# Performance work log

Measured on AMD Instinct MI355X. Metric: run time of the kernel, lower is better.

## Reference

```python
"""One inference step of one layer of a hybrid streaming encoder. The layer runs two parallel token mixers, RWKV-7 time mixing and Mamba-2 SSD, and merges them with sigmoid gates. It is wrapped in a macaron pair of half-step SwiGLU FFNs, uses DeepNorm post-LayerNorm, and is preceded by 16 Hymba-style meta tokens.

The layer computes, per token:
  x <- LN1(ALPHA*x + 0.5*SwiGLU1(x))
  p  = x @ w_in        (one combined projection; columns = [RWKV r,k,v,decay-lora,aaa-lora,gate-lora | SSM z, xBC, dt | gates])
  yA = RWKV7(token-shift(p_rw))  -> @ w_rw_out
  yB = Mamba2-SSD(conv(xBC), z, dt) -> @ w_ssm_out
  x <- LN2(ALPHA*x + (sig(gA)*yA + sig(gB)*yB) @ w_out)
  x <- LN3(ALPHA*x + 0.5*SwiGLU2(x))

Inputs:
  x_prompt  (BATCH, SEQ, D_MODEL)
  x_sample  (DEC_BATCH, DEC_SEQ, D_MODEL)
  state_rwkv_shift (DEPTH, DEC_BATCH, 1, RW_SHIFT_COLS)                 previous token's projected RWKV columns
  state_wkv        (DEPTH, DEC_BATCH, RW_HEADS, RW_HEAD, RW_HEAD)       RWKV-7 matrix state [value, key]
  state_conv       (DEPTH, DEC_BATCH, CONV_W-1, CONV_DIM)               last 3 pre-conv xBC rows
  state_ssm        (DEPTH, DEC_BATCH, SSM_HEADS, SSM_HEAD, SSM_STATE)   SSD state
  then the weights (leading DEPTH axis) and meta_tokens (N_META, D_MODEL).

Returns the tuple
  (y_prompt (BATCH,SEQ,D_MODEL), y_sample (DEC_BATCH,DEC_SEQ,D_MODEL),
   p_shift (DEPTH,BATCH,1,RW_SHIFT_COLS), p_wkv (DEPTH,BATCH,RW_HEADS,RW_HEAD,RW_HEAD),
   p_conv (DEPTH,BATCH,CONV_W-1,CONV_DIM), p_ssm (DEPTH,BATCH,SSM_HEADS,SSM_HEAD,SSM_STATE),
   s_shift, s_wkv, s_conv, s_ssm  (same layouts with DEC_BATCH)).
"""
import math
import jax, jax.numpy as jnp
from jax import lax

D_MODEL = 2048
BATCH = 4
SEQ = 2048
DEPTH = 1
DEC_BATCH = 16
DEC_SEQ = 16

CHUNK = 64
N_META = 16
PROMPT_PAD = (-N_META) % CHUNK
RW_HEAD = 64
RW_DIM = D_MODEL // 2
RW_HEADS = RW_DIM // RW_HEAD
RW_DECAY_LORA = 96
RW_AAA_LORA = 96
RW_GATE_LORA = 256
RW_SHIFT_COLS = 3 * RW_DIM + RW_DECAY_LORA + RW_AAA_LORA + RW_GATE_LORA
RW_SPLITS = (RW_DIM, 2 * RW_DIM, 3 * RW_DIM, 3 * RW_DIM + RW_DECAY_LORA, 3 * RW_DIM + RW_DECAY_LORA + RW_AAA_LORA)
RW_GN_EPS = 64e-5
SSM_HEAD = 64
SSM_DIM = D_MODEL
SSM_HEADS = SSM_DIM // SSM_HEAD
SSM_GROUPS = 4
SSM_HPG = SSM_HEADS // SSM_GROUPS
SSM_STATE = 128
CONV_W = 4
CONV_DIM = SSM_DIM + 2 * SSM_GROUPS * SSM_STATE
RMS_EPS = 1e-5
N_IN = RW_SHIFT_COLS + SSM_DIM + CONV_DIM + SSM_HEADS + 2 * D_MODEL
IN_SPLITS = (RW_SHIFT_COLS, RW_SHIFT_COLS + SSM_DIM, RW_SHIFT_COLS + SSM_DIM + CONV_DIM, RW_SHIFT_COLS + SSM_DIM + CONV_DIM + SSM_HEADS)
D_FF = 5632
LN_EPS = 1e-5
ALPHA = (2 * DEPTH) ** 0.25
BETA = (8 * DEPTH) ** -0.25


def layer_norm(x, g, b):
    xf = x.astype(jnp.float32)
    mu = jnp.mean(xf, axis=-1, keepdims=True)
    var = jnp.mean(jnp.square(xf - mu), axis=-1, keepdims=True)
    return ((xf - mu) * lax.rsqrt(var + LN_EPS) * g + b).astype(x.dtype)


def swiglu(x, w_gu, w_dn):
    g, u = jnp.split(x @ w_gu, 2, axis=-1)
    return (jax.nn.silu(g) * u) @ w_dn


def token_shift(p, hist, mu):
    prev = jnp.concatenate([hist.astype(p.dtype), p[:, :-1]], axis=1)
    return p + (prev - p) * mu, p[:, -1:]


def causal_dwconv(u, hist, w, b):
    l = u.shape[1]
    full = jnp.concatenate([hist.astype(u.dtype), u], axis=1)
    out = b + sum(full[:, i:i + l] * w[i] for i in range(CONV_W))
    return out, full[:, l:]


def rwkv7_mix(p_rw, shift_hist, wkv0, rw_mu, rw_w0, rw_w2, rw_a0, rw_a2, rw_g2, rw_kk, rw_ka, rw_rk, rw_gn_w, rw_gn_b):
    f32 = jnp.float32
    ps, new_shift = token_shift(p_rw, shift_hist, rw_mu)
    r, k, v, wd, ad, gd = jnp.split(ps, RW_SPLITS, axis=-1)
    b, l = r.shape[:2]
    w_log = -jax.nn.softplus(-(rw_w0 + jnp.tanh(wd) @ rw_w2).astype(f32)) - 0.5
    decay = jnp.exp(-jnp.exp(w_log))
    a = jax.nn.sigmoid((rw_a0 + ad @ rw_a2).astype(f32))
    g = jax.nn.sigmoid(gd) @ rw_g2
    hd = lambda t: t.reshape(b, l, RW_HEADS, RW_HEAD).astype(f32)
    r, k, v, decay, a = hd(r), hd(k), hd(v), hd(decay), hd(a)
    kk = k * rw_kk
    kk = kk / jnp.maximum(jnp.linalg.norm(kk, axis=-1, keepdims=True), 1e-12)
    k = k * (1.0 + (a - 1.0) * rw_ka)

    def step(S, inp):
        r_t, w_t, k_t, v_t, kk_t, a_t = inp
        sa = jnp.einsum('bhvk,bhk->bhv', S, -kk_t)
        S = S * w_t[:, :, None, :] + sa[..., None] * (kk_t * a_t)[:, :, None, :] + v_t[..., None] * k_t[:, :, None, :]
        return S, jnp.einsum('bhvk,bhk->bhv', S, r_t)

    tm = lambda t: jnp.moveaxis(t, 1, 0)
    wkv_t, y = lax.scan(step, wkv0.astype(f32), (tm(r), tm(decay), tm(k), tm(v), tm(kk), tm(a)))
    y = jnp.moveaxis(y, 0, 1)
    mu = jnp.mean(y, axis=-1, keepdims=True)
    var = jnp.mean(jnp.square(y - mu), axis=-1, keepdims=True)
    yn = ((y - mu) * lax.rsqrt(var + RW_GN_EPS)).reshape(b, l, RW_DIM) * rw_gn_w + rw_gn_b
    bonus = (jnp.sum(r * k * rw_rk, axis=-1, keepdims=True) * v).reshape(b, l, RW_DIM)
    out = ((yn + bonus) * g).astype(p_rw.dtype)
    return out, new_shift, wkv_t.astype(wkv0.dtype)


def ssd_scan(x, dt, a, bm, cm, h0, chunk):
    b, l = x.shape[:2]
    nc = l // chunk
    x = x.reshape(b, nc, chunk, SSM_GROUPS, SSM_HPG, SSM_HEAD)
    dt = dt.reshape(b, nc, chunk, SSM_GROUPS, SSM_HPG)
    bm = bm.reshape(b, nc, chunk, SSM_GROUPS, SSM_STATE)
    cm = cm.reshape(b, nc, chunk, SSM_GROUPS, SSM_STATE)
    acs = jnp.cumsum(dt * a.reshape(SSM_GROUPS, SSM_HPG), axis=2)
    xdt = x * dt[..., None]
    causal = jnp.tril(jnp.ones((chunk, chunk), dtype=bool))[:, :, None, None]
    seg = acs[:, :, :, None] - acs[:, :, None, :]
    lmat = jnp.exp(jnp.where(causal, seg, -jnp.inf))
    cb = jnp.einsum('bcign,bcjgn->bcijg', cm, bm)
    y_diag = jnp.einsum('bcijgh,bcjghp->bcighp', cb[..., None] * lmat, xdt)
    to_end = jnp.exp(acs[:, :, -1:] - acs)
    states = jnp.einsum('bcjgn,bcjghp->bcghpn', bm, xdt * to_end[..., None])
    chunk_decay = jnp.exp(acs[:, :, -1])

    def carry(h, inp):
        st, dec = inp
        return h * dec[..., None, None] + st, h

    h0g = h0.reshape(b, SSM_GROUPS, SSM_HPG, SSM_HEAD, SSM_STATE)
    h_t, h_in = lax.scan(carry, h0g, (jnp.moveaxis(states, 1, 0), jnp.moveaxis(chunk_decay, 1, 0)))
    h_in = jnp.moveaxis(h_in, 0, 1)
    y_off = jnp.einsum('bcign,bcghpn->bcighp', cm, h_in) * jnp.exp(acs)[..., None]
    y = (y_diag + y_off).reshape(b, l, SSM_HEADS, SSM_HEAD)
    return y, h_t.reshape(b, SSM_HEADS, SSM_HEAD, SSM_STATE)


def mamba2_mix(p_z, p_xbc, p_dt, conv_hist, ssm0, pad, chunk, conv_w, conv_b, dt_bias, a_log, d_skip, ssm_norm_w):
    f32 = jnp.float32
    xbc, new_conv = causal_dwconv(p_xbc, conv_hist, conv_w, conv_b)
    xbc = jax.nn.silu(xbc)
    xs, bm, cm = jnp.split(xbc, (SSM_DIM, SSM_DIM + SSM_GROUPS * SSM_STATE), axis=-1)
    b, l = xs.shape[:2]
    dt = jax.nn.softplus((p_dt + dt_bias).astype(f32))
    a = -jnp.exp(a_log.astype(f32))
    xh = xs.reshape(b, l, SSM_HEADS, SSM_HEAD).astype(f32)
    bm = bm.reshape(b, l, SSM_GROUPS, SSM_STATE).astype(f32)
    cm = cm.reshape(b, l, SSM_GROUPS, SSM_STATE).astype(f32)
    padf = lambda t: jnp.pad(t, ((0, 0), (pad, 0)) + ((0, 0),) * (t.ndim - 2))
    y, ssm_t = ssd_scan(padf(xh), padf(dt), a, padf(bm), padf(cm), ssm0.astype(f32), chunk)
    y = y[:, pad:] + xh * d_skip[:, None]
    y = y.reshape(b, l, SSM_DIM) * jax.nn.silu(p_z.astype(f32))
    yg = y.reshape(b, l, SSM_GROUPS, SSM_DIM // SSM_GROUPS)
    yg = yg * lax.rsqrt(jnp.mean(jnp.square(yg), axis=-1, keepdims=True) + RMS_EPS)
    out = (yg.reshape(b, l, SSM_DIM) * ssm_norm_w).astype(p_z.dtype)
    return out, new_conv, ssm_t.astype(ssm0.dtype)


def trunk_layer(x, shift_hist, wkv0, conv_hist, ssm0, pad, chunk, lw):
    x = layer_norm(ALPHA * x + 0.5 * swiglu(x, lw['ffn1_gu'], lw['ffn1_dn']), lw['ln1_g'], lw['ln1_b'])
    proj = x @ lw['w_in']
    p_rw, p_z, p_xbc, p_dt, p_gate = jnp.split(proj, IN_SPLITS, axis=-1)
    y_rw, new_shift, wkv_t = rwkv7_mix(p_rw, shift_hist, wkv0, lw['rw_mu'], lw['rw_w0'], lw['rw_w2'], lw['rw_a0'], lw['rw_a2'], lw['rw_g2'], lw['rw_kk'], lw['rw_ka'], lw['rw_rk'], lw['rw_gn_w'], lw['rw_gn_b'])
    y_ssm, new_conv, ssm_t = mamba2_mix(p_z, p_xbc, p_dt, conv_hist, ssm0, pad, chunk, lw['conv_w'], lw['conv_b'], lw['dt_bias'], lw['a_log'], lw['d_skip'], lw['ssm_norm_w'])
    g_a, g_b = jnp.split(jax.nn.sigmoid(p_gate + lw['b_gate']), 2, axis=-1)
    merged = g_a * (y_rw @ lw['w_rw_out']) + g_b * (y_ssm @ lw['w_ssm_out'])
    x = layer_norm(ALPHA * x + merged @ lw['w_out'], lw['ln2_g'], lw['ln2_b'])
    x = layer_norm(ALPHA * x + 0.5 * swiglu(x, lw['ffn2_gu'], lw['ffn2_dn']), lw['ln3_g'], lw['ln3_b'])
    return x, new_shift, wkv_t, new_conv, ssm_t


def setup_inputs(seed: int = 0) -> dict:
    key = jax.random.key(seed)
    ks = iter(jax.random.split(key, 64))

    def nrm(shape, scale):
        return jax.random.normal(next(ks), shape, jnp.float32) * scale

    def unif(shape, lo, hi):
        return jax.random.uniform(next(ks), shape, jnp.float32, lo, hi)

    L = DEPTH
    dt0 = jnp.exp(unif((L, SSM_HEADS), math.log(1e-3), math.log(1e-1)))
    return {
        'x_prompt': nrm((BATCH, SEQ, D_MODEL), 1.0),
        'x_sample': nrm((DEC_BATCH, DEC_SEQ, D_MODEL), 1.0),
        'state_rwkv_shift': nrm((L, DEC_BATCH, 1, RW_SHIFT_COLS), 1.0),
        'state_wkv': nrm((L, DEC_BATCH, RW_HEADS, RW_HEAD, RW_HEAD), 0.3),
        'state_conv': nrm((L, DEC_BATCH, CONV_W - 1, CONV_DIM), 1.0),
        'state_ssm': nrm((L, DEC_BATCH, SSM_HEADS, SSM_HEAD, SSM_STATE), 0.1),
        'meta_tokens': nrm((N_META, D_MODEL), 1.0),
        'ffn1_gu': nrm((L, D_MODEL, 2 * D_FF), D_MODEL ** -0.5),
        'ffn1_dn': nrm((L, D_FF, D_MODEL), BETA * D_FF ** -0.5),
        'ln1_g': 1.0 + nrm((L, D_MODEL), 0.02),
        'ln1_b': nrm((L, D_MODEL), 0.02),
        'w_in': nrm((L, D_MODEL, N_IN), D_MODEL ** -0.5),
        'b_gate': nrm((L, 2 * D_MODEL), 0.1),
        'rw_mu': unif((L, RW_SHIFT_COLS), 0.0, 1.0),
        'rw_w0': unif((L, RW_DIM), -6.0, -1.0),
        'rw_w2': nrm((L, RW_DECAY_LORA, RW_DIM), 0.1 * RW_DECAY_LORA ** -0.5),
        'rw_a0': nrm((L, RW_DIM), 0.1),
        'rw_a2': nrm((L, RW_AAA_LORA, RW_DIM), RW_AAA_LORA ** -0.5),
        'rw_g2': nrm((L, RW_GATE_LORA, RW_DIM), RW_GATE_LORA ** -0.5),
        'rw_kk': 0.85 + nrm((L, RW_HEADS, RW_HEAD), 0.02),
        'rw_ka': 1.0 + nrm((L, RW_HEADS, RW_HEAD), 0.02),
        'rw_rk': nrm((L, RW_HEADS, RW_HEAD), 0.1),
        'rw_gn_w': 1.0 + nrm((L, RW_DIM), 0.02),
        'rw_gn_b': nrm((L, RW_DIM), 0.02),
        'conv_w': nrm((L, CONV_W, CONV_DIM), CONV_W ** -0.5),
        'conv_b': nrm((L, CONV_DIM), 0.02),
        'dt_bias': dt0 + jnp.log(-jnp.expm1(-dt0)),
        'a_log': jnp.log(unif((L, SSM_HEADS), 1.0, 16.0)),
        'd_skip': 1.0 + nrm((L, SSM_HEADS), 0.1),
        'ssm_norm_w': 1.0 + nrm((L, SSM_DIM), 0.02),
        'w_rw_out': nrm((L, RW_DIM, D_MODEL), RW_DIM ** -0.5),
        'w_ssm_out': nrm((L, SSM_DIM, D_MODEL), SSM_DIM ** -0.5),
        'w_out': nrm((L, D_MODEL, D_MODEL), BETA * D_MODEL ** -0.5),
        'ln2_g': 1.0 + nrm((L, D_MODEL), 0.02),
        'ln2_b': nrm((L, D_MODEL), 0.02),
        'ffn2_gu': nrm((L, D_MODEL, 2 * D_FF), D_MODEL ** -0.5),
        'ffn2_dn': nrm((L, D_FF, D_MODEL), BETA * D_FF ** -0.5),
        'ln3_g': 1.0 + nrm((L, D_MODEL), 0.02),
        'ln3_b': nrm((L, D_MODEL), 0.02),
    }


def reference(x_prompt, x_sample, state_rwkv_shift, state_wkv, state_conv, state_ssm, meta_tokens,
              ffn1_gu, ffn1_dn, ln1_g, ln1_b, w_in, b_gate, rw_mu, rw_w0, rw_w2, rw_a0, rw_a2, rw_g2,
              rw_kk, rw_ka, rw_rk, rw_gn_w, rw_gn_b, conv_w, conv_b, dt_bias, a_log, d_skip, ssm_norm_w,
              w_rw_out, w_ssm_out, w_out, ln2_g, ln2_b, ffn2_gu, ffn2_dn, ln3_g, ln3_b):
    weights = {
        'ffn1_gu': ffn1_gu, 'ffn1_dn': ffn1_dn, 'ln1_g': ln1_g, 'ln1_b': ln1_b, 'w_in': w_in, 'b_gate': b_gate,
        'rw_mu': rw_mu, 'rw_w0': rw_w0, 'rw_w2': rw_w2, 'rw_a0': rw_a0, 'rw_a2': rw_a2, 'rw_g2': rw_g2,
        'rw_kk': rw_kk, 'rw_ka': rw_ka, 'rw_rk': rw_rk, 'rw_gn_w': rw_gn_w, 'rw_gn_b': rw_gn_b,
        'conv_w': conv_w, 'conv_b': conv_b, 'dt_bias': dt_bias, 'a_log': a_log, 'd_skip': d_skip,
        'ssm_norm_w': ssm_norm_w, 'w_rw_out': w_rw_out, 'w_ssm_out': w_ssm_out, 'w_out': w_out,
        'ln2_g': ln2_g, 'ln2_b': ln2_b, 'ffn2_gu': ffn2_gu, 'ffn2_dn': ffn2_dn, 'ln3_g': ln3_g, 'ln3_b': ln3_b,
    }
    b = x_prompt.shape[0]
    dtp = x_prompt.dtype
    xp = jnp.concatenate([jnp.broadcast_to(meta_tokens.astype(dtp)[None], (b, N_META, D_MODEL)), x_prompt], axis=1)
    xs = x_sample
    p_shift, p_wkv, p_conv, p_ssm = [], [], [], []
    s_shift, s_wkv, s_conv, s_ssm = [], [], [], []
    for layer in range(DEPTH):
        lw = {name: w[layer] for name, w in weights.items()}
        xp, ps_, pw_, pc_, pm_ = trunk_layer(
            xp,
            jnp.zeros((b, 1, RW_SHIFT_COLS), dtp),
            jnp.zeros((b, RW_HEADS, RW_HEAD, RW_HEAD), dtp),
            jnp.zeros((b, CONV_W - 1, CONV_DIM), dtp),
            jnp.zeros((b, SSM_HEADS, SSM_HEAD, SSM_STATE), dtp),
            PROMPT_PAD, CHUNK, lw)
        xs, ss_, sw_, sc_, sm_ = trunk_layer(
            xs, state_rwkv_shift[layer], state_wkv[layer], state_conv[layer], state_ssm[layer],
            0, xs.shape[1], lw)
        p_shift.append(ps_); p_wkv.append(pw_); p_conv.append(pc_); p_ssm.append(pm_)
        s_shift.append(ss_); s_wkv.append(sw_); s_conv.append(sc_); s_ssm.append(sm_)
    y_prompt = xp[:, N_META:]
    return (y_prompt, xs, jnp.stack(p_shift), jnp.stack(p_wkv), jnp.stack(p_conv), jnp.stack(p_ssm),
            jnp.stack(s_shift), jnp.stack(s_wkv), jnp.stack(s_conv), jnp.stack(s_ssm))
```

## Files before the change

kernel.hip:

```cpp
#include <hip/hip_runtime.h>
#include <hip/hip_cooperative_groups.h>
#include <cstdio>
#include <cstdint>
namespace cg = cooperative_groups;

#ifndef MK_SINGLE_LAUNCH
#define MK_SINGLE_LAUNCH 1
#endif

namespace pg8 {
#define PG8_LAS __attribute__((address_space(3)))
typedef unsigned short bf16_t;
typedef short bf16x8 __attribute__((ext_vector_type(8)));
typedef float f32x4 __attribute__((ext_vector_type(4)));
typedef unsigned u32x4 __attribute__((ext_vector_type(4)));
constexpr int BM = 256, BK = 64, HALF = 128, HTB = HALF * BK * 2  , STAGE_BYTES = 8 * HTB, NXCD = 8, WGM = 8;

__host__ __device__ __forceinline__ int lds_byte(int r, int c) { const int st = (r >> 4) * 2 + (c >> 5), rr = r & 15, cc = c & 31, ob = rr * 64 + cc * 2; return st * 1024 + (ob ^ (((ob >> 9) & 1) << 5)); }
__host__ __device__ __forceinline__ void stage_rc(int b, int& R, int& C) { const int st = b / 1024, sb = b % 1024, swz = sb ^ (((sb >> 9) & 1) << 5); R = (st >> 1) * 16 + swz / 64; C = (st & 1) * 32 + (swz % 64) / 2; }
__host__ __device__ __forceinline__ int perm32(int rho) { const int n = rho >> 4, i = rho & 15; return 8 * (i >> 2) + 4 * n + (i & 3); }

struct Unit { int pm, pn; };
struct Gemm { const bf16_t* A; const bf16_t* Bt; int M, N, K; };

struct StaticOrder {
    int nM, nN, nwg, G, c;
    __host__ __device__ void init(int M, int N, int G_, int c_) { nM = M / BM; nN = N / BM; nwg = nM * nN; G = G_; c = c_; }
    __host__ __device__ bool next(int i, Unit& u) const {
        const long L = (long)i * G + c; if (L >= nwg) return false;
        int wgid = (int)L; { const int q = nwg / NXCD, r = nwg % NXCD, xcd = wgid % NXCD, off = wgid / NXCD; wgid = (xcd < r ? xcd * (q + 1) : r * (q + 1) + (xcd - r) * q) + off; }
        const int nig = WGM * nN, gid = wgid / nig, fm = gid * WGM, gsz = (nM - fm) < WGM ? (nM - fm) : WGM;
        u.pm = fm + ((wgid % nig) % gsz); u.pn = (wgid % nig) / gsz; return true;
    }
    __device__ __forceinline__ void a_ready(const Unit&) const {}
    __device__ __forceinline__ void done(const Unit&) const {}
};

__device__ __forceinline__ unsigned cvt_pk_bf16(float lo, float hi) { unsigned r; asm volatile("v_cvt_pk_bf16_f32 %0, %1, %2" : "=v"(r) : "v"(lo), "v"(hi)); return r; }

__device__ __forceinline__ float bf2f(unsigned short h) { return __uint_as_float(((unsigned)h) << 16); }
__device__ __forceinline__ float bflo(unsigned w) { return __uint_as_float(w << 16); }
__device__ __forceinline__ float bfhi(unsigned w) { return __uint_as_float(w & 0xffff0000u); }
__device__ __forceinline__ float sigm(float x) { return 1.0f / (1.0f + __expf(-x)); }
__device__ __forceinline__ float silu_(float x) { return x / (1.0f + __expf(-x)); }
typedef unsigned u32x2 __attribute__((ext_vector_type(2)));

enum { EM_SWIGLU = 0, EM_RESID = 1, EM_WIN = 2, EM_LORA = 3, EM_M1 = 4, EM_M2 = 5 };
struct EpiGen {
    static constexpr bool AFTER_DRAIN = false;
    int mode; bool PERM;
    void* o0; void* o1; void* o2; const void* i0; const void* i1; const float* f0; const float* f1;
    float alpha, scale;
    __device__ __forceinline__ void operator()(const f32x4 (&acc)[2][2][4][2], const Unit& u, int wr, int wc, int fr, int fq) const {
        const int row0 = u.pm * BM + wr * 64 + fr;
        if (mode == EM_SWIGLU) {
            bf16_t* O = (bf16_t*)o0; const int col0 = u.pn * 128 + wc * 32 + 8 * fq;
#pragma unroll
            for (int ai = 0; ai < 2; ++ai)
#pragma unroll
                for (int m = 0; m < 4; ++m) { bf16_t* rowp = O + (size_t)(row0 + ai * HALF + m * 16) * 5632 + col0;
                    const f32x4 g0 = acc[ai][0][m][0], g1 = acc[ai][0][m][1], u0 = acc[ai][1][m][0], u1 = acc[ai][1][m][1];
                    f32x4 v0, v1;
#pragma unroll
                    for (int j = 0; j < 4; ++j) { v0[j] = silu_(g0[j]) * u0[j]; v1[j] = silu_(g1[j]) * u1[j]; }
                    u32x4 w; w.x = cvt_pk_bf16(v0[0], v0[1]); w.y = cvt_pk_bf16(v0[2], v0[3]); w.z = cvt_pk_bf16(v1[0], v1[1]); w.w = cvt_pk_bf16(v1[2], v1[3]);
                    *(u32x4*)rowp = w; }
        } else if (mode == EM_RESID) {
            float* C = (float*)o0; const bf16_t* R = (const bf16_t*)i0; const int col0 = u.pn * BM + wc * 32 + 4 * fq;
#pragma unroll
            for (int ai = 0; ai < 2; ++ai)
#pragma unroll
                for (int m = 0; m < 4; ++m) { const size_t off = (size_t)(row0 + ai * HALF + m * 16) * 2048 + col0;
#pragma unroll
                    for (int bj = 0; bj < 2; ++bj)
#pragma unroll
                        for (int n = 0; n < 2; ++n) { const u32x2 rv = *(const u32x2*)(R + off + bj * HALF + n * 16);
                            f32x4 o; o[0] = alpha * bflo(rv.x) + scale * acc[ai][bj][m][n][0]; o[1] = alpha * bfhi(rv.x) + scale * acc[ai][bj][m][n][1];
                            o[2] = alpha * bflo(rv.y) + scale * acc[ai][bj][m][n][2]; o[3] = alpha * bfhi(rv.y) + scale * acc[ai][bj][m][n][3];
                            *(f32x4*)(C + off + bj * HALF + n * 16) = o; } }
        } else if (mode == EM_WIN) {
            const int pn = u.pn; bf16_t* O; int ld, colt, act;
            if (pn < 14) { O = (bf16_t*)o0; ld = 3584; colt = pn * BM; act = 0; }
            else if (pn < 22) { O = (bf16_t*)o0 + (size_t)8704 * 3584; ld = 2048; colt = (pn - 14) * BM; act = 1; }
            else if (pn < 34) { O = (bf16_t*)o0 + (size_t)8704 * (3584 + 2048); ld = 3072; colt = (pn - 22) * BM; act = 0; }
            else { O = (bf16_t*)o0 + (size_t)8704 * (3584 + 2048 + 3072); ld = 4096; colt = (pn - 34) * BM; act = 2; }
            const int col0 = colt + wc * 32 + 8 * fq;
            f32x4 bv[2][2];
#pragma unroll
            for (int bj = 0; bj < 2; ++bj)
#pragma unroll
                for (int n = 0; n < 2; ++n) bv[bj][n] = (act == 2) ? *(const f32x4*)(f0 + col0 + bj * HALF + 4 * n) : (f32x4){0.f, 0.f, 0.f, 0.f};
#pragma unroll
            for (int ai = 0; ai < 2; ++ai)
#pragma unroll
                for (int m = 0; m < 4; ++m) { bf16_t* rowp = O + (size_t)(row0 + ai * HALF + m * 16) * ld + col0;
#pragma unroll
                    for (int bj = 0; bj < 2; ++bj) { f32x4 v0 = acc[ai][bj][m][0] + bv[bj][0], v1 = acc[ai][bj][m][1] + bv[bj][1];
                        if (act == 1) {
#pragma unroll
                            for (int j = 0; j < 4; ++j) { v0[j] = silu_(v0[j]); v1[j] = silu_(v1[j]); } }
                        else if (act == 2) {
#pragma unroll
                            for (int j = 0; j < 4; ++j) { v0[j] = sigm(v0[j]); v1[j] = sigm(v1[j]); } }
                        u32x4 w; w.x = cvt_pk_bf16(v0[0], v0[1]); w.y = cvt_pk_bf16(v0[2], v0[3]); w.z = cvt_pk_bf16(v1[0], v1[1]); w.w = cvt_pk_bf16(v1[2], v1[3]);
                        *(u32x4*)(rowp + bj * HALF) = w; } }
        } else if (mode == EM_LORA) {
            const int pn = u.pn; const int col0 = (pn & 3) * BM + wc * 32 + 4 * fq;
            if (pn < 4) {
#pragma unroll
                for (int ai = 0; ai < 2; ++ai)
#pragma unroll
                    for (int m = 0; m < 4; ++m) { const size_t off = (size_t)(row0 + ai * HALF + m * 16) * 1024 + col0;
#pragma unroll
                        for (int bj = 0; bj < 2; ++bj)
#pragma unroll
                            for (int n = 0; n < 2; ++n) { const int c = col0 + bj * HALF + n * 16; const f32x4 a = acc[ai][bj][m][n]; const f32x4 b = *(const f32x4*)(f0 + c); f32x4 o;
#pragma unroll
                                for (int j = 0; j < 4; ++j) o[j] = __expf(-0.6065306597f * sigm(a[j] + b[j]));
                                *(f32x4*)((float*)o0 + off + bj * HALF + n * 16) = o; } }
            } else if (pn < 8) {
#pragma unroll
                for (int ai = 0; ai < 2; ++ai)
#pragma unroll
                    for (int m = 0; m < 4; ++m) { const size_t off = (size_t)(row0 + ai * HALF + m * 16) * 1024 + col0;
#pragma unroll
                        for (int bj = 0; bj < 2; ++bj)
#pragma unroll
                            for (int n = 0; n < 2; ++n) { const int c = col0 + bj * HALF + n * 16; const f32x4 a = acc[ai][bj][m][n]; const f32x4 b = *(const f32x4*)(f1 + c);
                                u32x2 w; w.x = cvt_pk_bf16(sigm(a[0] + b[0]), sigm(a[1] + b[1])); w.y = cvt_pk_bf16(sigm(a[2] + b[2]), sigm(a[3] + b[3]));
                                *(u32x2*)((bf16_t*)o1 + off + bj * HALF + n * 16) = w; } }
            } else {
#pragma unroll
                for (int ai = 0; ai < 2; ++ai)
#pragma unroll
                    for (int m = 0; m < 4; ++m) { const size_t off = (size_t)(row0 + ai * HALF + m * 16) * 1024 + col0;
#pragma unroll
                        for (int bj = 0; bj < 2; ++bj)
#pragma unroll
                            for (int n = 0; n < 2; ++n) { const f32x4 a = acc[ai][bj][m][n];
                                u32x2 w; w.x = cvt_pk_bf16(a[0], a[1]); w.y = cvt_pk_bf16(a[2], a[3]); *(u32x2*)((bf16_t*)o2 + off + bj * HALF + n * 16) = w; } }
            }
        } else if (mode == EM_M1) {
            float* C = (float*)o0; const bf16_t* Gt = (const bf16_t*)i0; const int col0 = u.pn * BM + wc * 32 + 4 * fq;
#pragma unroll
            for (int ai = 0; ai < 2; ++ai)
#pragma unroll
                for (int m = 0; m < 4; ++m) { const size_t r = (size_t)(row0 + ai * HALF + m * 16);
#pragma unroll
                    for (int bj = 0; bj < 2; ++bj)
#pragma unroll
                        for (int n = 0; n < 2; ++n) { const int c = col0 + bj * HALF + n * 16; const u32x2 gv = *(const u32x2*)(Gt + r * 4096 + c); const f32x4 a = acc[ai][bj][m][n];
                            f32x4 o; o[0] = bflo(gv.x) * a[0]; o[1] = bfhi(gv.x) * a[1]; o[2] = bflo(gv.y) * a[2]; o[3] = bfhi(gv.y) * a[3];
                            *(f32x4*)(C + r * 2048 + c) = o; } }
        } else {
            bf16_t* O = (bf16_t*)o0; const bf16_t* Gt = (const bf16_t*)i0; const float* T1 = (const float*)i1; const int col0 = u.pn * BM + wc * 32 + 8 * fq;
#pragma unroll
            for (int ai = 0; ai < 2; ++ai)
#pragma unroll
                for (int m = 0; m < 4; ++m) { const size_t r = (size_t)(row0 + ai * HALF + m * 16);
#pragma unroll
                    for (int bj = 0; bj < 2; ++bj) { const int c = col0 + bj * HALF; const u32x4 gv = *(const u32x4*)(Gt + r * 4096 + 2048 + c);
                        const f32x4 t0 = *(const f32x4*)(T1 + r * 2048 + c), t1 = *(const f32x4*)(T1 + r * 2048 + c + 4); const f32x4 a0 = acc[ai][bj][m][0], a1 = acc[ai][bj][m][1];
                        u32x4 w; w.x = cvt_pk_bf16(t0[0] + bflo(gv.x) * a0[0], t0[1] + bfhi(gv.x) * a0[1]); w.y = cvt_pk_bf16(t0[2] + bflo(gv.y) * a0[2], t0[3] + bfhi(gv.y) * a0[3]);
                        w.z = cvt_pk_bf16(t1[0] + bflo(gv.z) * a1[0], t1[1] + bfhi(gv.z) * a1[1]); w.w = cvt_pk_bf16(t1[2] + bflo(gv.w) * a1[2], t1[3] + bfhi(gv.w) * a1[3]);
                        *(u32x4*)(O + r * 2048 + c) = w; } }
        }
    }
};
template <class Epi, class Sched, bool ALIGN_EPI = false, bool SP2 = false>
__device__ __forceinline__ void gemm_phase(PG8_LAS unsigned char* lds, const Gemm g, const Sched& S, const Epi& E) {
    const int tid = threadIdx.x, wid = __builtin_amdgcn_readfirstlane(tid >> 6), lane = tid & 63, wr = wid >> 2, wc = wid & 3, fr = lane & 15, fq = lane >> 4;
    const int K = g.K, nt = K / BK;
    unsigned voffA[2], voffB[2];
#pragma unroll
    for (int i = 0; i < 2; ++i) { int R, C; stage_rc(tid * 16 + i * 8192, R, C); const int Rb = E.PERM ? ((R & ~31) + perm32(R & 31)) : R;
        voffA[i] = (unsigned)(R * K + C) * 2u; voffB[i] = (unsigned)(Rb * K + C) * 2u; }
    const size_t kstep = (size_t)(BK * 2);
    const size_t hstep = (size_t)HALF * K * 2;
    const size_t tstep = 2 * hstep;
    const unsigned ldsw = (unsigned)wid * 1024u;
    const int aoff = lds_byte(wr * 64 + fr, fq * 8), boff = lds_byte(wc * 32 + fr, fq * 8);
#define PG8_SA(b, h) (((b) * 2 + (h)) * HTB)
#define PG8_SB(b, h) ((4 + (b) * 2 + (h)) * HTB)
#define PG8_STAGE(bufoff, gbase, voff) do { _Pragma("unroll") for (int _i = 0; _i < 2; ++_i) \
        __builtin_amdgcn_global_load_lds((const unsigned*)((const char*)(gbase) + (voff)[_i]), (PG8_LAS unsigned*)(lds + (bufoff) + ldsw + _i * 8192), 16, 0, 0); } while (0)
#define PG8_LDA(dst, b, h) do { _Pragma("unroll") for (int m = 0; m < 4; ++m) _Pragma("unroll") for (int k = 0; k < 2; ++k) dst[m][k] = *(const PG8_LAS bf16x8*)(lds + PG8_SA(b, h) + aoff + m * 2048 + k * 1024); } while (0)
#define PG8_LDB(dst, b, h) do { _Pragma("unroll") for (int n = 0; n < 2; ++n) _Pragma("unroll") for (int k = 0; k < 2; ++k) dst[n][k] = *(const PG8_LAS bf16x8*)(lds + PG8_SB(b, h) + boff + n * 2048 + k * 1024); } while (0)
#define PG8_MMA(ai, bj, At, Bt) do { __builtin_amdgcn_s_setprio(1); _Pragma("unroll") for (int m = 0; m < 4; ++m) _Pragma("unroll") for (int n = 0; n < 2; ++n) _Pragma("unroll") for (int k = 0; k < 2; ++k) \
        acc[ai][bj][m][n] = __builtin_amdgcn_mfma_f32_16x16x32_bf16(Bt[n][k], At[m][k], acc[ai][bj][m][n], 0, 0, 0); __builtin_amdgcn_s_setprio(0); } while (0)
#define PG8_WAIT_V(n) asm volatile("s_waitcnt vmcnt(" #n ")" ::: "memory")
#define PG8_WAIT_L(n) asm volatile("s_waitcnt lgkmcnt(" #n ")" ::: "memory")
#define PG8_BAR __builtin_amdgcn_s_barrier()
#define PG8_SCHED __builtin_amdgcn_sched_barrier(0)
    Unit cur, nxt; int ui = 0;
    if (!S.next(0, cur)) return;
    f32x4 acc[2][2][4][2];
#pragma unroll
    for (int a = 0; a < 2; ++a)
#pragma unroll
        for (int b = 0; b < 2; ++b)
#pragma unroll
            for (int m = 0; m < 4; ++m)
#pragma unroll
                for (int n = 0; n < 2; ++n) acc[a][b][m][n] = (f32x4){0.f, 0.f, 0.f, 0.f};
    bf16x8 At[4][2], B0[2][2], B1[2][2];
    const char* cA = (const char*)g.A + (size_t)cur.pm * tstep; const char* cB = (const char*)g.Bt + (size_t)cur.pn * tstep;
    S.a_ready(cur);
    if constexpr (SP2) {
        PG8_STAGE(PG8_SB(0, 0), cB, voffB); PG8_STAGE(PG8_SB(0, 1), cB + hstep, voffB); PG8_STAGE(PG8_SA(0, 0), cA, voffA); PG8_STAGE(PG8_SA(0, 1), cA + hstep, voffA);
        if (wr == 1) PG8_BAR;
        PG8_WAIT_V(2); PG8_BAR;
        PG8_STAGE(PG8_SB(1, 0), cB + kstep, voffB); PG8_STAGE(PG8_SA(1, 0), cA + kstep, voffA); PG8_STAGE(PG8_SB(1, 1), cB + hstep + kstep, voffB);
        PG8_WAIT_V(6); PG8_BAR;
    } else {
        PG8_STAGE(PG8_SB(0, 0), cB, voffB); PG8_STAGE(PG8_SA(0, 0), cA, voffA); PG8_STAGE(PG8_SB(0, 1), cB + hstep, voffB); PG8_STAGE(PG8_SA(0, 1), cA + hstep, voffA);
        if (wr == 1) PG8_BAR;
        PG8_WAIT_V(4); PG8_BAR;
        PG8_STAGE(PG8_SB(1, 0), cB + kstep, voffB); PG8_STAGE(PG8_SA(1, 0), cA + kstep, voffA); PG8_STAGE(PG8_SB(1, 1), cB + hstep + kstep, voffB);
        PG8_WAIT_V(6); PG8_BAR;
    }
    for (;;) {
        const bool has_next = S.next(ui + 1, nxt);
        const char* nA = has_next ? (const char*)g.A + (size_t)nxt.pm * tstep : cA; const char* nB = has_next ? (const char*)g.Bt + (size_t)nxt.pn * tstep : cB;
        for (int t = 0; t < nt; t += 2) {
            const bool last = (t == nt - 2);
            const char* a1 = cA + (size_t)(t + 1) * kstep;
            const char* a2 = last ? nA : cA + (size_t)(t + 2) * kstep; const char* b2 = last ? nB : cB + (size_t)(t + 2) * kstep;
            const char* a3 = a2 + kstep; const char* b3 = b2 + kstep;
            if (last && has_next) S.a_ready(nxt);
            if constexpr (SP2) {
            PG8_LDB(B0, 0, 0); PG8_LDB(B1, 0, 1); PG8_SCHED; PG8_LDA(At, 0, 0); PG8_STAGE(PG8_SA(1, 1), a1 + hstep, voffA);
            PG8_WAIT_V(8); PG8_WAIT_L(0); PG8_BAR; PG8_MMA(0, 0, At, B0); PG8_MMA(0, 1, At, B1); PG8_BAR; PG8_SCHED;
            PG8_LDA(At, 0, 1); PG8_STAGE(PG8_SB(0, 0), b2, voffB); PG8_STAGE(PG8_SB(0, 1), b2 + hstep, voffB); PG8_STAGE(PG8_SA(0, 0), a2, voffA);
            PG8_WAIT_V(8); PG8_WAIT_L(0); PG8_BAR; PG8_MMA(1, 0, At, B0); PG8_MMA(1, 1, At, B1); PG8_BAR; PG8_SCHED;
            PG8_LDB(B0, 1, 0); PG8_LDB(B1, 1, 1); PG8_SCHED; PG8_LDA(At, 1, 0); PG8_STAGE(PG8_SA(0, 1), a2 + hstep, voffA);
            PG8_WAIT_V(8); PG8_WAIT_L(0); PG8_BAR; PG8_MMA(0, 0, At, B0); PG8_MMA(0, 1, At, B1); PG8_BAR; PG8_SCHED;
            PG8_LDA(At, 1, 1); PG8_STAGE(PG8_SB(1, 0), b3, voffB); PG8_STAGE(PG8_SB(1, 1), b3 + hstep, voffB); PG8_STAGE(PG8_SA(1, 0), a3, voffA);
            PG8_WAIT_V(8); PG8_WAIT_L(0); PG8_BAR; PG8_MMA(1, 0, At, B0); PG8_MMA(1, 1, At, B1); PG8_BAR; PG8_SCHED;
            } else {
            PG8_LDB(B0, 0, 0); PG8_SCHED; PG8_LDA(At, 0, 0); PG8_STAGE(PG8_SA(1, 1), a1 + hstep, voffA);
            PG8_WAIT_L(8); PG8_BAR; PG8_WAIT_L(0); PG8_MMA(0, 0, At, B0); PG8_BAR; PG8_SCHED;
            PG8_LDB(B1, 0, 1); PG8_STAGE(PG8_SB(0, 0), b2, voffB);
            PG8_BAR; PG8_WAIT_L(0); PG8_MMA(0, 1, At, B1); PG8_BAR;
            PG8_LDA(At, 0, 1); PG8_STAGE(PG8_SA(0, 0), a2, voffA);
            PG8_BAR; PG8_WAIT_L(0); PG8_MMA(1, 0, At, B0); PG8_BAR; PG8_SCHED;
            PG8_STAGE(PG8_SB(0, 1), b2 + hstep, voffB);
            PG8_WAIT_V(6); PG8_BAR; PG8_MMA(1, 1, At, B1); PG8_BAR;
            PG8_LDB(B0, 1, 0); PG8_SCHED; PG8_LDA(At, 1, 0); PG8_STAGE(PG8_SA(0, 1), a2 + hstep, voffA);
            PG8_WAIT_L(8); PG8_BAR; PG8_WAIT_L(0); PG8_MMA(0, 0, At, B0); PG8_BAR; PG8_SCHED;
            PG8_LDB(B1, 1, 1); PG8_STAGE(PG8_SB(1, 0), b3, voffB);
            PG8_BAR; PG8_WAIT_L(0); PG8_MMA(0, 1, At, B1); PG8_BAR;
            PG8_LDA(At, 1, 1); PG8_STAGE(PG8_SA(1, 0), a3, voffA);
            PG8_BAR; PG8_WAIT_L(0); PG8_MMA(1, 0, At, B0); PG8_BAR; PG8_SCHED;
            PG8_STAGE(PG8_SB(1, 1), b3 + hstep, voffB);
            PG8_WAIT_V(6); PG8_BAR; PG8_MMA(1, 1, At, B1); PG8_BAR;
            }
        }
        if constexpr (ALIGN_EPI) { if (wr == 0) PG8_BAR; }
        if constexpr (!Epi::AFTER_DRAIN) { E(acc, cur, wr, wc, fr, fq); S.done(cur); }
        if (!has_next) break;
#pragma unroll
        for (int a = 0; a < 2; ++a)
#pragma unroll
            for (int b = 0; b < 2; ++b)
#pragma unroll
                for (int m = 0; m < 4; ++m)
#pragma unroll
                    for (int n = 0; n < 2; ++n) acc[a][b][m][n] = (f32x4){0.f, 0.f, 0.f, 0.f};
        cur = nxt; cA = nA; cB = nB; ++ui;
        if constexpr (ALIGN_EPI) { if (wr == 1) PG8_BAR; }
    }
    PG8_WAIT_V(0);
    if constexpr (!ALIGN_EPI) { if (wr == 0) PG8_BAR; }
    PG8_BAR;
    if constexpr (Epi::AFTER_DRAIN) { E.fused(acc, cur, wr, wc, fr, fq, lds, wid, lane); S.done(cur); }
#undef PG8_SA
#undef PG8_SB
#undef PG8_STAGE
#undef PG8_LDA
#undef PG8_LDB
#undef PG8_MMA
#undef PG8_WAIT_V
#undef PG8_WAIT_L
#undef PG8_BAR
#undef PG8_SCHED
}
}

#define LAS __attribute__((address_space(3)))
typedef unsigned short bf16;
typedef float f32x4 __attribute__((ext_vector_type(4)));
typedef unsigned u32x4 __attribute__((ext_vector_type(4)));
typedef unsigned u32x2 __attribute__((ext_vector_type(2)));
typedef short bf16x8 __attribute__((ext_vector_type(8)));
using pg8::bf2f; using pg8::bflo; using pg8::bfhi; using pg8::sigm; using pg8::silu_; using pg8::cvt_pk_bf16;

constexpr int D = 2048, FF = 5632, NB = 4, SEQ = 2048, NMETA = 16, PADR = 48, LP = 2112  , TP = 2064  ;
constexpr int SB = 16, SS = 16, MP = NB * LP  , MROWS = MP + SB * SS  ;
constexpr int RWD = 1024, RWH = 16, SHC = 3520, CONVD = 3072, SSMH = 32, SSMN = 128, NINP = 12800;
constexpr int PRW_LD = 3584, Z_LD = 2048, XBC_LD = 3072, GATE_LD = 4096;
constexpr float LN_EPS = 1e-5f, ALPHA = 1.189207115f  , GN_EPS = 64e-5f, RMS_EPS = 1e-5f;
constexpr int NPHASE = 17;
constexpr int LDS_BYTES = 147456;

enum { I_XP = 0, I_XS, I_SSH, I_SWKV, I_SCONV, I_SSSM, I_META, I_GU1, I_DN1, I_LN1G, I_LN1B, I_WIN, I_BGATE, I_MU, I_W0, I_W2, I_A0, I_A2, I_G2, I_KK, I_KA, I_RK, I_GNW, I_GNB,
       I_CONVW, I_CONVB, I_DTB, I_ALOG, I_DSKIP, I_NORMW, I_RWO, I_SSMO, I_WO, I_LN2G, I_LN2B, I_GU2, I_DN2, I_LN3G, I_LN3B, N_IN };
constexpr size_t O_YP = 0, O_YS = 16777216, O_PSH = 17301504, O_PWKV = 17315584, O_PCONV = 17577728, O_PSSM = 17614592, O_SSH = 18663168, O_SWKV = 18719488, O_SCONV = 19768064, O_SSSM = 19915520, O_END = 24109824;
constexpr size_t MiB = 1u << 20;
constexpr size_t WS_SBON = 1 * MiB, WS_RWOT = 2 * MiB, WS_SSMOT = 6 * MiB, WS_WOT = 14 * MiB, WS_LORAT = 22 * MiB, WS_WBIG = 25 * MiB, WS_XB = 91 * MiB, WS_ACT = 125 * MiB, WS_PROJ = 219 * MiB, WS_YRW = 432 * MiB, WS_END = 449 * MiB;
constexpr size_t WS_GUT = WS_WBIG, WS_DNT = WS_WBIG + 44 * MiB, WS_WINT = WS_WBIG, WS_WDEC = WS_WBIG, WS_GBUF = WS_WBIG + 34 * MiB, WS_MERGED = WS_WBIG;
constexpr size_t WS_R = WS_ACT, WS_KP = WS_ACT + 17 * MiB, WS_V = WS_ACT + 34 * MiB, WS_KK = WS_ACT + 51 * MiB, WS_BB = WS_ACT + 68 * MiB, WS_ALORA = WS_ACT + 85 * MiB, WS_T1 = WS_ACT;
constexpr size_t WS_PRW = WS_PROJ, WS_Z = WS_PRW + (size_t)MROWS * PRW_LD * 2, WS_XBC = WS_Z + (size_t)MROWS * Z_LD * 2, WS_GATE = WS_XBC + (size_t)MROWS * XBC_LD * 2, WS_PRE = WS_PROJ;
static_assert(WS_GATE + (size_t)MROWS * GATE_LD * 2 <= WS_YRW, "proj region");
static_assert(WS_ALORA + (size_t)MROWS * 512 * 2 <= WS_PROJ, "act region");

struct Params { const float* in[N_IN]; float* out; unsigned char* ws; int ph_lo, ph_hi; };

__device__ __forceinline__ int opaque_idx(int i) { asm volatile("" : "+s"(i)); return i; }
#define PIN(i) (p.in[opaque_idx(i)])
struct Ctx { int tid, lane, wave, gw, ngw; LAS unsigned char* lds; };

__device__ __forceinline__ float wave_sum(float v) {
#pragma unroll
    for (int o = 1; o < 64; o <<= 1) v += __shfl_xor(v, o);
    return v;
}
__device__ __forceinline__ unsigned pk2(float lo, float hi) { return cvt_pk_bf16(lo, hi); }
__device__ __forceinline__ float softplus_(float x) { return fmaxf(x, 0.f) + __logf(1.f + __expf(-fabsf(x))); }

__device__ __forceinline__ const float* xrow_ptr(const Params& p, int row) {
    if (row < MP) { const int b = row / LP, q = row - b * LP; if (q < PADR) return nullptr; const int t = q - PADR;
        return t < NMETA ? PIN(I_META) + (size_t)t * D : PIN(I_XP) + ((size_t)b * SEQ + (t - NMETA)) * D; }
    return PIN(I_XS) + (size_t)(row - MP) * D;
}
__device__ __forceinline__ float* yrow_ptr(const Params& p, int row) {
    if (row < MP) { const int b = row / LP, q = row - b * LP; if (q < PADR + NMETA) return nullptr; return p.out + O_YP + ((size_t)b * SEQ + (q - PADR - NMETA)) * D; }
    return p.out + O_YS + (size_t)(row - MP) * D;
}
__device__ __forceinline__ bool row_is_pad(int row) { return row < MP && (row % LP) < PADR; }

__device__ __forceinline__ void phase_convert_x(const Params& p, const Ctx& c) {
    bf16* XB = (bf16*)(p.ws + WS_XB);
    for (int row = c.gw; row < MROWS; row += c.ngw) { const float* src = xrow_ptr(p, row); u32x2* dst = (u32x2*)(XB + (size_t)row * D);
#pragma unroll
        for (int j = 0; j < 8; ++j) { f32x4 v = src ? ((const f32x4*)src)[c.lane + 64 * j] : (f32x4){0.f, 0.f, 0.f, 0.f}; u32x2 w; w.x = pk2(v[0], v[1]); w.y = pk2(v[2], v[3]); dst[c.lane + 64 * j] = w; } }
}
enum { MAP_ID = 0, MAP_GU = 1, MAP_WIN = 2 };
__device__ __forceinline__ int map_src_col(int kind, int c) {
    if (kind == MAP_ID) return c;
    if (kind == MAP_GU) { const int pn = c >> 8, bj = (c >> 7) & 1, r = c & 127; return bj * FF + 128 * pn + r; }
    if (c < 3520) return c; if (c < 3552) return 8640 + (c - 3520); if (c < 3584) return -1; if (c < 5632) return 3520 + (c - 3584); if (c < 8704) return 5568 + (c - 5632); return 8672 + (c - 8704);
}
__device__ __forceinline__ void transpose_w(const float* W, int K, int Nsrc, bf16* WT, int ndst, int kind, const Ctx& c) {
    LAS float* scr = (LAS float*)(c.lds + c.wave * 8704);
    const int nblk = ndst / 32, nitems = (K / 64) * nblk, lane = c.lane;
    for (int it = c.gw; it < nitems; it += c.ngw) {
        const int kb = it / nblk, nb = it - kb * nblk, k0 = 64 * kb, n0 = 32 * nb; const int sc = map_src_col(kind, n0);
        if (sc >= 0) {
#pragma unroll 8
            for (int i = 0; i < 32; ++i) { const int kk = 2 * i + (lane >> 5); scr[kk * 33 + (lane & 31)] = W[(size_t)(k0 + kk) * Nsrc + sc + (lane & 31)]; }
        } else {
#pragma unroll 8
            for (int i = 0; i < 32; ++i) { const int kk = 2 * i + (lane >> 5); scr[kk * 33 + (lane & 31)] = 0.f; }
        }
        asm volatile("s_waitcnt lgkmcnt(0)" ::: "memory");
        const int cc = lane & 7;
#pragma unroll
        for (int j = 0; j < 4; ++j) { const int n = (lane >> 3) + 8 * j; const LAS float* s = scr + (8 * cc) * 33 + n;
            u32x4 o; o.x = pk2(s[0 * 33], s[1 * 33]); o.y = pk2(s[2 * 33], s[3 * 33]); o.z = pk2(s[4 * 33], s[5 * 33]); o.w = pk2(s[6 * 33], s[7 * 33]);
            *(u32x4*)(WT + (size_t)(n0 + n) * K + k0 + 8 * cc) = o; }
        asm volatile("s_waitcnt lgkmcnt(0)" ::: "memory");
    }
}
__device__ __forceinline__ void build_lorat(const Params& p, const Ctx& c) {
    bf16* LT = (bf16*)(p.ws + WS_LORAT); const float* w2 = PIN(I_W2); const float* a2 = PIN(I_A2); const float* g2 = PIN(I_G2);
    const int gt = blockIdx.x * 512 + c.tid, ngt = gridDim.x * 512;
    for (int idx = gt; idx < 3072 * 512; idx += ngt) { const int k = idx / 3072, n = idx - k * 3072; float v = 0.f;
        if (n < 1024) { if (k < 96) v = w2[k * 1024 + n]; }
        else if (n < 2048) { if (k >= 96 && k < 192) v = a2[(k - 96) * 1024 + (n - 1024)]; }
        else { if (k >= 256) v = g2[(k - 256) * 1024 + (n - 2048)]; }
        LT[(size_t)n * 512 + k] = (bf16)(pk2(v, 0.f) & 0xffffu); }
}
template <bool FINAL> __device__ __forceinline__ void phase_ln(const Params& p, const Ctx& c, const float* gam, const float* bet) {
    const float* PRE = (const float*)(p.ws + WS_PRE); bf16* XB = (bf16*)(p.ws + WS_XB);
    f32x4 gv[8], bv[8];
#pragma unroll
    for (int j = 0; j < 8; ++j) { gv[j] = ((const f32x4*)gam)[c.lane + 64 * j]; bv[j] = ((const f32x4*)bet)[c.lane + 64 * j]; }
    for (int row = c.gw; row < MROWS; row += c.ngw) {
        float* yo = nullptr; if (FINAL) { yo = yrow_ptr(p, row); if (!yo) continue; }
        const f32x4* src = (const f32x4*)(PRE + (size_t)row * D); f32x4 v[8]; float s = 0.f;
#pragma unroll
        for (int j = 0; j < 8; ++j) { v[j] = src[c.lane + 64 * j]; s += (v[j][0] + v[j][1]) + (v[j][2] + v[j][3]); }
        const float mean = wave_sum(s) * (1.f / D); float q = 0.f;
#pragma unroll
        for (int j = 0; j < 8; ++j) { v[j] = v[j] - mean; q += (v[j][0] * v[j][0] + v[j][1] * v[j][1]) + (v[j][2] * v[j][2] + v[j][3] * v[j][3]); }
        const float rstd = 1.f / sqrtf(wave_sum(q) * (1.f / D) + LN_EPS);
#pragma unroll
        for (int j = 0; j < 8; ++j) { const f32x4 o = v[j] * rstd * gv[j] + bv[j];
            if (FINAL) ((f32x4*)yo)[c.lane + 64 * j] = o;
            else { u32x2 w; w.x = pk2(o[0], o[1]); w.y = pk2(o[2], o[3]); ((u32x2*)(XB + (size_t)row * D))[c.lane + 64 * j] = w; } }
    }
}
__device__ __forceinline__ void phase_prep1(const Params& p, const Ctx& c) {
    const bf16* PRW = (const bf16*)(p.ws + WS_PRW); const bf16* XBC = (const bf16*)(p.ws + WS_XBC); bf16* AL = (bf16*)(p.ws + WS_ALORA); const float* mu = PIN(I_MU);
    for (int row = c.gw; row < MROWS; row += c.ngw) {
        bf16* al = AL + (size_t)row * 512;
        if (row_is_pad(row)) {
#pragma unroll
            for (int i = 0; i < 8; ++i) al[c.lane + 64 * i] = 0; continue; }
        const bf16* cur = PRW + (size_t)row * PRW_LD; const bf16* prv = nullptr; const float* prvf = nullptr;
        if (row < MP) { if ((row % LP) != PADR) prv = cur - PRW_LD; }
        else { const int s = row - MP; if ((s & 15) != 0) prv = cur - PRW_LD; else prvf = PIN(I_SSH) + (size_t)(s >> 4) * SHC; }
#pragma unroll
        for (int i = 0; i < 7; ++i) { const int col = 3072 + c.lane + 64 * i; const float pc = bf2f(cur[col]); const float pp = prv ? bf2f(prv[col]) : (prvf ? prvf[col] : 0.f);
            const float ps = pc + (pp - pc) * mu[col]; const int lc = c.lane + 64 * i;
            if (lc < 96) al[lc] = (bf16)(pk2(tanhf(ps), 0.f) & 0xffffu);
            else if (lc < 192) al[lc] = (bf16)(pk2(ps, 0.f) & 0xffffu);
            else al[256 + (lc - 192)] = (bf16)(pk2(sigm(ps), 0.f) & 0xffffu); }
        al[192 + c.lane] = 0;
    }
    const int gt = blockIdx.x * 512 + c.tid, ngt = gridDim.x * 512;
    for (int i = gt; i < NB * SHC; i += ngt) { const int b = i / SHC, col = i - b * SHC; p.out[O_PSH + i] = bf2f(PRW[(size_t)(b * LP + LP - 1) * PRW_LD + col]); }
    for (int i = gt; i < SB * SHC; i += ngt) { const int b = i / SHC, col = i - b * SHC; p.out[O_SSH + i] = bf2f(PRW[(size_t)(MP + b * SS + SS - 1) * PRW_LD + col]); }
    for (int i = gt; i < NB * 3 * CONVD; i += ngt) { const int b = i / (3 * CONVD), r = (i / CONVD) % 3, col = i % CONVD; p.out[O_PCONV + i] = bf2f(XBC[(size_t)(b * LP + LP - 3 + r) * XBC_LD + col]); }
    for (int i = gt; i < SB * 3 * CONVD; i += ngt) { const int b = i / (3 * CONVD), r = (i / CONVD) % 3, col = i % CONVD; p.out[O_SCONV + i] = bf2f(XBC[(size_t)(MP + b * SS + SS - 3 + r) * XBC_LD + col]); }
}
__device__ __forceinline__ float sum16(float v) { v += __shfl_xor(v, 1); v += __shfl_xor(v, 2); v += __shfl_xor(v, 4); v += __shfl_xor(v, 8); return v; }
__device__ __forceinline__ void ld4bf(const bf16* ptr, float (&o)[4]) { const u32x2 w = *(const u32x2*)ptr; o[0] = bflo(w.x); o[1] = bfhi(w.x); o[2] = bflo(w.y); o[3] = bfhi(w.y); }
__device__ __forceinline__ void st4bf(bf16* ptr, const float (&v)[4]) { u32x2 w; w.x = pk2(v[0], v[1]); w.y = pk2(v[2], v[3]); *(u32x2*)ptr = w; }
__device__ __forceinline__ void shifted4(const bf16* cur, const bf16* prv, const float* prvf, int col, const float* mu, float (&o)[4]) {
    float pc[4], pp[4]; ld4bf(cur + col, pc);
    if (prv) ld4bf(prv + col, pp); else if (prvf) { const f32x4 t = *(const f32x4*)(prvf + col); pp[0] = t[0]; pp[1] = t[1]; pp[2] = t[2]; pp[3] = t[3]; } else { pp[0] = pp[1] = pp[2] = pp[3] = 0.f; }
    const f32x4 m = *(const f32x4*)(mu + col);
#pragma unroll
    for (int j = 0; j < 4; ++j) o[j] = pc[j] + (pp[j] - pc[j]) * m[j];
}
__device__ __forceinline__ void phase_prep2(const Params& p, const Ctx& c) {
    const bf16* PRW = (const bf16*)(p.ws + WS_PRW); bf16* R = (bf16*)(p.ws + WS_R); bf16* KP = (bf16*)(p.ws + WS_KP); bf16* V = (bf16*)(p.ws + WS_V); bf16* KK = (bf16*)(p.ws + WS_KK); bf16* BB = (bf16*)(p.ws + WS_BB);
    float* SBON = (float*)(p.ws + WS_SBON); const float* mu = PIN(I_MU);
    const int t4 = c.tid & 255, ch = 4 * t4, head = t4 >> 4;
    const f32x4 wkk = *(const f32x4*)(PIN(I_KK) + ch), wka = *(const f32x4*)(PIN(I_KA) + ch), wrk = *(const f32x4*)(PIN(I_RK) + ch);
    for (int row = blockIdx.x * 2 + (c.tid >> 8); row < MROWS; row += gridDim.x * 2) {
        if (row_is_pad(row)) continue;
        const bf16* cur = PRW + (size_t)row * PRW_LD; const bf16* prv = nullptr; const float* prvf = nullptr;
        if (row < MP) { if ((row % LP) != PADR) prv = cur - PRW_LD; }
        else { const int s = row - MP; if ((s & 15) != 0) prv = cur - PRW_LD; else prvf = PIN(I_SSH) + (size_t)(s >> 4) * SHC; }
        float r[4], k[4], v[4], a[4];
        shifted4(cur, prv, prvf, ch, mu, r); shifted4(cur, prv, prvf, 1024 + ch, mu, k); shifted4(cur, prv, prvf, 2048 + ch, mu, v);
        ld4bf(BB + (size_t)row * RWD + ch, a);
        float kk[4], ss = 0.f;
#pragma unroll
        for (int j = 0; j < 4; ++j) { kk[j] = k[j] * wkk[j]; ss += kk[j] * kk[j]; }
        ss = sum16(ss); const float inv = 1.f / fmaxf(sqrtf(ss), 1e-12f);
        float kp[4], bb[4], sb = 0.f;
#pragma unroll
        for (int j = 0; j < 4; ++j) { kk[j] *= inv; kp[j] = k[j] * (1.f + (a[j] - 1.f) * wka[j]); bb[j] = kk[j] * a[j]; sb += r[j] * kp[j] * wrk[j]; }
        sb = sum16(sb);
        const size_t o = (size_t)row * RWD + ch;
        st4bf(R + o, r); st4bf(KP + o, kp); st4bf(V + o, v); st4bf(KK + o, kk); st4bf(BB + o, bb);
        if ((t4 & 15) == 0) SBON[(size_t)row * RWH + head] = sb;
    }
}
__device__ __forceinline__ void phase_post(const Params& p, const Ctx& c) {
    const float* YRAW = p.out; const bf16* V = (const bf16*)(p.ws + WS_V); const bf16* G = (const bf16*)(p.ws + WS_GBUF); const float* SBON = (const float*)(p.ws + WS_SBON); bf16* YRW = (bf16*)(p.ws + WS_YRW);
    { const int t4 = c.tid & 255, ch = 4 * t4, head = t4 >> 4;
      const f32x4 gw = *(const f32x4*)(PIN(I_GNW) + ch), gb = *(const f32x4*)(PIN(I_GNB) + ch);
      for (int row = blockIdx.x * 2 + (c.tid >> 8); row < MROWS; row += gridDim.x * 2) {
        const size_t o = (size_t)row * RWD + ch;
        if (row_is_pad(row)) { u32x2 z; z.x = 0; z.y = 0; *(u32x2*)(YRW + o) = z; continue; }
        const f32x4 y = *(const f32x4*)(YRAW + o); float v[4], g[4]; ld4bf(V + o, v); ld4bf(G + o, g);
        const float mean = sum16((y[0] + y[1]) + (y[2] + y[3])) * (1.f / 64.f);
        float d[4], q = 0.f;
#pragma unroll
        for (int j = 0; j < 4; ++j) { d[j] = y[j] - mean; q += d[j] * d[j]; }
        const float rstd = 1.f / sqrtf(sum16(q) * (1.f / 64.f) + GN_EPS); const float sb = SBON[(size_t)row * RWH + head];
        float ov[4];
#pragma unroll
        for (int j = 0; j < 4; ++j) ov[j] = (d[j] * rstd * gw[j] + gb[j] + sb * v[j]) * g[j];
        st4bf(YRW + o, ov);
      } }
    { bf16* Z = (bf16*)(p.ws + WS_Z); const float* nw = PIN(I_NORMW);
      for (int it = c.gw; it < MROWS * 4; it += c.ngw) { const int row = it >> 2, g = it & 3; bf16* ptr = Z + (size_t)row * Z_LD + g * 512 + c.lane * 8;
        const u32x4 w = *(const u32x4*)ptr; float v[8] = {bflo(w.x), bfhi(w.x), bflo(w.y), bfhi(w.y), bflo(w.z), bfhi(w.z), bflo(w.w), bfhi(w.w)};
        float ss = 0.f;
#pragma unroll
        for (int j = 0; j < 8; ++j) ss += v[j] * v[j];
        const float rs = 1.f / sqrtf(wave_sum(ss) * (1.f / 512.f) + RMS_EPS);
        const f32x4 n0 = *(const f32x4*)(nw + g * 512 + c.lane * 8), n1 = *(const f32x4*)(nw + g * 512 + c.lane * 8 + 4);
        u32x4 o; o.x = pk2(v[0] * rs * n0[0], v[1] * rs * n0[1]); o.y = pk2(v[2] * rs * n0[2], v[3] * rs * n0[3]); o.z = pk2(v[4] * rs * n1[0], v[5] * rs * n1[1]); o.w = pk2(v[6] * rs * n1[2], v[7] * rs * n1[3]);
        *(u32x4*)ptr = o; } }
}

constexpr int SC_CH = 32;
constexpr int SC_BUF = 6 * SC_CH * 64 * 4;
__device__ __forceinline__ float dpp_sum8(float x) {
    x += __builtin_bit_cast(float, __builtin_amdgcn_update_dpp(0, __builtin_bit_cast(int, x), 0xB1, 0xF, 0xF, true));
    x += __builtin_bit_cast(float, __builtin_amdgcn_update_dpp(0, __builtin_bit_cast(int, x), 0x4E, 0xF, 0xF, true));
    x += __builtin_bit_cast(float, __builtin_amdgcn_update_dpp(0, __builtin_bit_cast(int, x), 0x141, 0xF, 0xF, true));
    return x;
}
__device__ __forceinline__ void scan_stage(const Params& p, const Ctx& c, LAS float* buf, int row0, int h, int steps, int lt  ) {
    const int i = lt >> 3, ch0 = (lt & 7) * 8;
    if (i < steps) {
        const size_t o = (size_t)(row0 + i) * RWD + h * 64 + ch0;
        const u32x4 wr = *(const u32x4*)((const bf16*)(p.ws + WS_R) + o), wk = *(const u32x4*)((const bf16*)(p.ws + WS_KP) + o), wv = *(const u32x4*)((const bf16*)(p.ws + WS_V) + o),
                    wkk = *(const u32x4*)((const bf16*)(p.ws + WS_KK) + o), wb = *(const u32x4*)((const bf16*)(p.ws + WS_BB) + o);
        const f32x4 d0 = *(const f32x4*)((const float*)(p.ws + WS_WDEC) + o), d1 = *(const f32x4*)((const float*)(p.ws + WS_WDEC) + o + 4);
        LAS f32x4* dst = (LAS f32x4*)(buf + i * 64 + ch0);
#define SC_PUT(arr, V_) do { dst[(arr) * (SC_CH * 16)] = (f32x4){bflo(V_.x), bfhi(V_.x), bflo(V_.y), bfhi(V_.y)}; dst[(arr) * (SC_CH * 16) + 1] = (f32x4){bflo(V_.z), bfhi(V_.z), bflo(V_[3]), bfhi(V_[3])}; } while (0)
        SC_PUT(0, wr); dst[1 * (SC_CH * 16)] = d0; dst[1 * (SC_CH * 16) + 1] = d1; SC_PUT(2, wk); SC_PUT(3, wkk); SC_PUT(4, wb); SC_PUT(5, wv);
#undef SC_PUT
    }
}
__device__ __forceinline__ void rwkv_scan_unit(const Params& p, const Ctx& c, int s, int h, int hf) {
    const bool prompt = s < NB; const int row_base = prompt ? s * LP + PADR : MP + (s - NB) * SS; const int T = prompt ? TP : SS;
    const int nch = (T + SC_CH - 1) / SC_CH;
    LAS float* buf0 = (LAS float*)c.lds; LAS float* buf1 = (LAS float*)(c.lds + SC_BUF);
    const bool comp = c.wave < 4; const int lane = c.lane, ks = lane & 7, vrow = 32 * hf + 8 * (c.wave & 3) + (lane >> 3);
    float S[8];
#pragma unroll
    for (int j = 0; j < 8; ++j) S[j] = 0.f;
    if (comp && !prompt) { const float* st = PIN(I_SWKV) + (((size_t)(s - NB) * RWH + h) * 64 + vrow) * 64 + ks * 8;
        const f32x4 a = *(const f32x4*)st, b = *(const f32x4*)(st + 4); S[0] = a[0]; S[1] = a[1]; S[2] = a[2]; S[3] = a[3]; S[4] = b[0]; S[5] = b[1]; S[6] = b[2]; S[7] = b[3]; }
    __syncthreads();
    scan_stage(p, c, buf0, row_base, h, T < SC_CH ? T : SC_CH, c.tid & 255);
    __syncthreads();
    float* yout = p.out;
    for (int cix = 0; cix < nch; ++cix) {
        LAS float* cur = (cix & 1) ? buf1 : buf0; LAS float* nxt = (cix & 1) ? buf0 : buf1;
        const int t0 = cix * SC_CH; const int steps = (T - t0) < SC_CH ? (T - t0) : SC_CH;
        if (!comp) { if (cix + 1 < nch) { const int t1 = t0 + SC_CH; scan_stage(p, c, nxt, row_base + t1, h, (T - t1) < SC_CH ? (T - t1) : SC_CH, c.tid - 256); } }
        else {
            const LAS float* bR = cur + ks * 8;
            f32x4 r0, r1, w0, w1, k0, k1, q0, q1, b0, b1; float vv;
#define SC_LOAD(i) do { const LAS float* bp = bR + (i) * 64; r0 = *(const LAS f32x4*)bp; r1 = *(const LAS f32x4*)(bp + 4); w0 = *(const LAS f32x4*)(bp + SC_CH * 64); w1 = *(const LAS f32x4*)(bp + SC_CH * 64 + 4); \
        k0 = *(const LAS f32x4*)(bp + 2 * SC_CH * 64); k1 = *(const LAS f32x4*)(bp + 2 * SC_CH * 64 + 4); q0 = *(const LAS f32x4*)(bp + 3 * SC_CH * 64); q1 = *(const LAS f32x4*)(bp + 3 * SC_CH * 64 + 4); \
        b0 = *(const LAS f32x4*)(bp + 4 * SC_CH * 64); b1 = *(const LAS f32x4*)(bp + 4 * SC_CH * 64 + 4); vv = cur[5 * SC_CH * 64 + (i) * 64 + vrow]; } while (0)
            SC_LOAD(0);
            for (int i = 0; i < steps; ++i) {
                const f32x4 cr0 = r0, cr1 = r1, cw0 = w0, cw1 = w1, ck0 = k0, ck1 = k1, cq0 = q0, cq1 = q1, cb0 = b0, cb1 = b1; const float cv = vv;
                const int in = (i + 1 < steps) ? i + 1 : i; SC_LOAD(in);
                float pa = S[0] * cq0[0] + S[1] * cq0[1], pb = S[2] * cq0[2] + S[3] * cq0[3]; pa += S[4] * cq1[0] + S[5] * cq1[1]; pb += S[6] * cq1[2] + S[7] * cq1[3];
                const float sa = -dpp_sum8(pa + pb);
                S[0] = S[0] * cw0[0] + (sa * cb0[0] + cv * ck0[0]); S[1] = S[1] * cw0[1] + (sa * cb0[1] + cv * ck0[1]); S[2] = S[2] * cw0[2] + (sa * cb0[2] + cv * ck0[2]); S[3] = S[3] * cw0[3] + (sa * cb0[3] + cv * ck0[3]);
                S[4] = S[4] * cw1[0] + (sa * cb1[0] + cv * ck1[0]); S[5] = S[5] * cw1[1] + (sa * cb1[1] + cv * ck1[1]); S[6] = S[6] * cw1[2] + (sa * cb1[2] + cv * ck1[2]); S[7] = S[7] * cw1[3] + (sa * cb1[3] + cv * ck1[3]);
                float ya = S[0] * cr0[0] + S[1] * cr0[1], yb = S[2] * cr0[2] + S[3] * cr0[3]; ya += S[4] * cr1[0] + S[5] * cr1[1]; yb += S[6] * cr1[2] + S[7] * cr1[3];
                const float y = dpp_sum8(ya + yb);
                if (ks == 0) yout[(size_t)(row_base + t0 + i) * RWD + h * 64 + vrow] = y;
            }
#undef SC_LOAD
        }
        __syncthreads();
    }
    if (comp) { float* so = p.out + (prompt ? O_PWKV + (((size_t)s * RWH + h) * 64 + vrow) * 64 : O_SWKV + (((size_t)(s - NB) * RWH + h) * 64 + vrow) * 64) + ks * 8;
        *(f32x4*)so = (f32x4){S[0], S[1], S[2], S[3]}; *(f32x4*)(so + 4) = (f32x4){S[4], S[5], S[6], S[7]}; }
}

constexpr int SD_RAW = 0, SD_G = 0, SD_CM = 43008, SD_BM = 60416, SD_HB = 77824, SD_BT = 95232, SD_XT = 113664, SD_XD = 122880, SD_XC = 132096, SD_DT = 141312, SD_ACS = 141568;
constexpr int RAW_LD = 320, CM_LD = 136, BT_LD = 72, XT_LD = 72;
__device__ __forceinline__ f32x4 mfma16(bf16x8 a, bf16x8 b, f32x4 c) { return __builtin_amdgcn_mfma_f32_16x16x32_bf16(a, b, c, 0, 0, 0); }
__device__ __forceinline__ void ssd_unit(const Params& p, const Ctx& c, int s, int hd) {
    const bool prompt = s < NB; const int row_base = prompt ? s * LP : MP + (s - NB) * SS; const int nchunks = prompt ? LP / 64 : 1; const int g = hd >> 3;
    const int tid = c.tid, lane = c.lane, w = c.wave, fr = lane & 15, fq = lane >> 4;
    const bf16* XBC = (const bf16*)(p.ws + WS_XBC); const bf16* PRW = (const bf16*)(p.ws + WS_PRW); bf16* Z = (bf16*)(p.ws + WS_Z);
    LAS bf16* RAW = (LAS bf16*)(c.lds + SD_RAW); LAS bf16* Gm = (LAS bf16*)(c.lds + SD_G); LAS bf16* CM = (LAS bf16*)(c.lds + SD_CM); LAS bf16* BM = (LAS bf16*)(c.lds + SD_BM); LAS bf16* HB = (LAS bf16*)(c.lds + SD_HB);
    LAS bf16* BT = (LAS bf16*)(c.lds + SD_BT); LAS bf16* XT = (LAS bf16*)(c.lds + SD_XT); LAS bf16* XD = (LAS bf16*)(c.lds + SD_XD); LAS bf16* XC = (LAS bf16*)(c.lds + SD_XC);
    LAS float* DT = (LAS float*)(c.lds + SD_DT); LAS float* ACS = (LAS float*)(c.lds + SD_ACS);
    const float* convw = PIN(I_CONVW); const float* convb = PIN(I_CONVB);
    const int xp = tid & 63, xch = hd * 64 + xp; float xw[4], xb = convb[xch];
#pragma unroll
    for (int i = 0; i < 4; ++i) xw[i] = convw[i * CONVD + xch];
    const int bn = tid & 127, bch = 2048 + g * 128 + bn, cch = 2560 + g * 128 + bn; float bw[4], cw[4], bb = convb[bch], cb = convb[cch];
#pragma unroll
    for (int i = 0; i < 4; ++i) { bw[i] = convw[i * CONVD + bch]; cw[i] = convw[i * CONVD + cch]; }
    const float dtb = PIN(I_DTB)[hd], aneg = -__expf(PIN(I_ALOG)[hd]), dsk = PIN(I_DSKIP)[hd];
    const int hpt = w & 3, hnt0 = (w >> 2) * 4;
    f32x4 hacc[4];
#pragma unroll
    for (int j = 0; j < 4; ++j) hacc[j] = (f32x4){0.f, 0.f, 0.f, 0.f};
    if (!prompt) { const float* st = PIN(I_SSSM) + ((size_t)(s - NB) * SSMH + hd) * 64 * 128;
#pragma unroll
        for (int j = 0; j < 4; ++j)
#pragma unroll
            for (int r = 0; r < 4; ++r) hacc[j][r] = st[(size_t)(hpt * 16 + fq * 4 + r) * 128 + (hnt0 + j) * 16 + fr]; }
    const int yit = w >> 1, ypt0 = (w & 1) * 2;
    __syncthreads();
    for (int cix = 0; cix < nchunks; ++cix) {
        for (int idx = tid; idx < 67 * 40; idx += 512) { const int rr = idx / 40, cc = idx - rr * 40; const int q = cix * 64 + rr - 3;
            const int col = cc < 8 ? hd * 64 + cc * 8 : (cc < 24 ? 2048 + g * 128 + (cc - 8) * 8 : 2560 + g * 128 + (cc - 24) * 8);
            u32x4 v = (u32x4){0u, 0u, 0u, 0u};
            if (prompt) { if (q >= PADR) v = *(const u32x4*)(XBC + (size_t)(row_base + q) * XBC_LD + col); }
            else { if (q >= 0 && q < SS) v = *(const u32x4*)(XBC + (size_t)(row_base + q) * XBC_LD + col);
                   else if (q < 0) { const float* hs = PIN(I_SCONV) + ((size_t)(s - NB) * 3 + (3 + q)) * CONVD + col; const f32x4 a = *(const f32x4*)hs, b = *(const f32x4*)(hs + 4);
                       v.x = pk2(a[0], a[1]); v.y = pk2(a[2], a[3]); v.z = pk2(b[0], b[1]); v.w = pk2(b[2], b[3]); } }
            *(LAS u32x4*)(RAW + rr * RAW_LD + cc * 8) = v; }
        if (w == 0) { const int q = cix * 64 + lane; const bool valid = prompt ? (q >= PADR) : (q < SS);
            float dtv = 0.f; if (valid) dtv = softplus_(bf2f(PRW[(size_t)(row_base + q) * PRW_LD + SHC + hd]) + dtb);
            float a = dtv * aneg;
#pragma unroll
            for (int o = 1; o < 64; o <<= 1) { const float t = __shfl_up(a, o); if (lane >= o) a += t; }
            DT[lane] = dtv; ACS[lane] = a; }
#pragma unroll
        for (int j = 0; j < 4; ++j)
#pragma unroll
            for (int r = 0; r < 4; ++r) HB[(hpt * 16 + fq * 4 + r) * CM_LD + (hnt0 + j) * 16 + fr] = (bf16)(pk2(hacc[j][r], 0.f) & 0xffffu);
        __syncthreads();
        const float acs_end = ACS[63];
#pragma unroll 2
        for (int i = 0; i < 8; ++i) { const int t = (tid >> 6) + 8 * i; const int q = cix * 64 + t; const bool valid = prompt ? (q >= PADR) : (q < SS);
            float a = xb;
#pragma unroll
            for (int k = 0; k < 4; ++k) a += bf2f(RAW[(t + k) * RAW_LD + xp]) * xw[k];
            a = valid ? silu_(a) : 0.f; const float xdt = a * DT[t];
            XC[t * XT_LD + xp] = (bf16)(pk2(a, 0.f) & 0xffffu); XT[xp * XT_LD + t] = (bf16)(pk2(xdt, 0.f) & 0xffffu); XD[xp * XT_LD + t] = (bf16)(pk2(xdt * __expf(acs_end - ACS[t]), 0.f) & 0xffffu); }
#pragma unroll 2
        for (int i = 0; i < 16; ++i) { const int t = (tid >> 7) + 4 * i; const int q = cix * 64 + t; const bool valid = prompt ? (q >= PADR) : (q < SS);
            float a = bb, b = cb;
#pragma unroll
            for (int k = 0; k < 4; ++k) { a += bf2f(RAW[(t + k) * RAW_LD + 64 + bn]) * bw[k]; b += bf2f(RAW[(t + k) * RAW_LD + 192 + bn]) * cw[k]; }
            a = valid ? silu_(a) : 0.f; b = valid ? silu_(b) : 0.f;
            const bf16 ab = (bf16)(pk2(a, 0.f) & 0xffffu); BM[t * CM_LD + bn] = ab; BT[bn * BT_LD + t] = ab; CM[t * CM_LD + bn] = (bf16)(pk2(b, 0.f) & 0xffffu); }
        __syncthreads();
        f32x4 yacc[2];
        { f32x4 cbacc[2] = {(f32x4){0.f, 0.f, 0.f, 0.f}, (f32x4){0.f, 0.f, 0.f, 0.f}}; yacc[0] = cbacc[0]; yacc[1] = cbacc[0];
#pragma unroll
          for (int kk = 0; kk < 4; ++kk) { const bf16x8 af = *(const LAS bf16x8*)(CM + (yit * 16 + fr) * CM_LD + kk * 32 + fq * 8);
#pragma unroll
              for (int j = 0; j < 2; ++j) { const bf16x8 bfm = *(const LAS bf16x8*)(BM + ((ypt0 + j) * 16 + fr) * CM_LD + kk * 32 + fq * 8); cbacc[j] = mfma16(af, bfm, cbacc[j]);
                  const bf16x8 hf = *(const LAS bf16x8*)(HB + ((ypt0 + j) * 16 + fr) * CM_LD + kk * 32 + fq * 8); yacc[j] = mfma16(af, hf, yacc[j]); } }
#pragma unroll
          for (int j = 0; j < 2; ++j)
#pragma unroll
              for (int r = 0; r < 4; ++r) { const int i = yit * 16 + fq * 4 + r, jj = (ypt0 + j) * 16 + fr; const float ai = ACS[i];
                  const float gv = (jj <= i) ? cbacc[j][r] * __expf(ai - ACS[jj]) : 0.f; Gm[i * XT_LD + jj] = (bf16)(pk2(gv, 0.f) & 0xffffu);
                  yacc[j][r] *= __expf(ai); } }
        { const float cd = __expf(acs_end);
#pragma unroll
          for (int j = 0; j < 4; ++j) hacc[j] = hacc[j] * cd;
#pragma unroll
          for (int kk = 0; kk < 2; ++kk) { const bf16x8 af = *(const LAS bf16x8*)(XD + (hpt * 16 + fr) * XT_LD + kk * 32 + fq * 8);
#pragma unroll
              for (int j = 0; j < 4; ++j) { const bf16x8 bfm = *(const LAS bf16x8*)(BT + ((hnt0 + j) * 16 + fr) * BT_LD + kk * 32 + fq * 8); hacc[j] = mfma16(af, bfm, hacc[j]); } } }
        __syncthreads();
#pragma unroll
        for (int kk = 0; kk < 2; ++kk) { const bf16x8 af = *(const LAS bf16x8*)(Gm + (yit * 16 + fr) * XT_LD + kk * 32 + fq * 8);
#pragma unroll
            for (int j = 0; j < 2; ++j) { const bf16x8 bfm = *(const LAS bf16x8*)(XT + ((ypt0 + j) * 16 + fr) * XT_LD + kk * 32 + fq * 8); yacc[j] = mfma16(af, bfm, yacc[j]); } }
#pragma unroll
        for (int j = 0; j < 2; ++j)
#pragma unroll
            for (int r = 0; r < 4; ++r) { const int i = yit * 16 + fq * 4 + r, pp = (ypt0 + j) * 16 + fr; const int q = cix * 64 + i;
                if (prompt || q < SS) { bf16* zp = Z + (size_t)(row_base + q) * Z_LD + hd * 64 + pp;
                    const float yv = (yacc[j][r] + bf2f(XC[i * XT_LD + pp]) * dsk) * bf2f(*zp); *zp = (bf16)(pk2(yv, 0.f) & 0xffffu); } }
        __syncthreads();
    }
    { float* so = p.out + (prompt ? O_PSSM + ((size_t)s * SSMH + hd) * 64 * 128 : O_SSSM + ((size_t)(s - NB) * SSMH + hd) * 64 * 128);
#pragma unroll
      for (int j = 0; j < 4; ++j)
#pragma unroll
          for (int r = 0; r < 4; ++r) so[(size_t)(hpt * 16 + fq * 4 + r) * 128 + (hnt0 + j) * 16 + fr] = hacc[j][r]; }
}
__device__ __forceinline__ void phase_mixers(const Params& p, const Ctx& c) {
    for (int u = blockIdx.x; u < 1280; u += gridDim.x) {
        int kind, s, h, hf = 0;
        if (u < 128) { kind = 0; s = (u >> 1) / RWH; h = (u >> 1) % RWH; hf = u & 1; }
        else if (u < 256) { kind = 1; s = (u - 128) / SSMH; h = (u - 128) % SSMH; }
        else if (u < 768) { const int v = u - 256; kind = 0; s = NB + (v >> 1) / RWH; h = (v >> 1) % RWH; hf = v & 1; }
        else { const int v = u - 768; kind = 1; s = NB + v / SSMH; h = v % SSMH; }
#if defined(PROBE_SCAN2)
        for (int rep_ = 0; rep_ < (kind == 0 ? 2 : 1); ++rep_)
#endif
#if defined(PROBE_NOSSD)
        if (kind == 0)
#endif
        { if (kind == 0) rwkv_scan_unit(p, c, s, h, hf); else ssd_unit(p, c, s, h); }
    }
}

__device__ __forceinline__ bool setup_gemm(const Params& p, int ph, pg8::Gemm& g, pg8::EpiGen& E) {
    unsigned char* ws = p.ws;
    E.o0 = nullptr; E.o1 = nullptr; E.o2 = nullptr; E.i0 = nullptr; E.i1 = nullptr; E.f0 = nullptr; E.f1 = nullptr; E.alpha = 0.f; E.scale = 0.f; E.mode = 0; E.PERM = false;
    switch (ph) {
    case 1: case 14: g.A = (const bf16*)(ws + WS_XB); g.Bt = (const bf16*)(ws + WS_GUT); g.M = MROWS; g.N = 2 * FF; g.K = D; E.mode = pg8::EM_SWIGLU; E.PERM = true; E.o0 = ws + WS_ACT; return true;
    case 2: case 15: g.A = (const bf16*)(ws + WS_ACT); g.Bt = (const bf16*)(ws + WS_DNT); g.M = MROWS; g.N = D; g.K = FF; E.mode = pg8::EM_RESID; E.o0 = ws + WS_PRE; E.i0 = ws + WS_XB; E.alpha = ALPHA; E.scale = 0.5f; return true;
    case 4: g.A = (const bf16*)(ws + WS_XB); g.Bt = (const bf16*)(ws + WS_WINT); g.M = MROWS; g.N = NINP; g.K = D; E.mode = pg8::EM_WIN; E.PERM = true; E.o0 = ws + WS_PRW; E.f0 = PIN(I_BGATE); return true;
    case 6: g.A = (const bf16*)(ws + WS_ALORA); g.Bt = (const bf16*)(ws + WS_LORAT); g.M = MROWS; g.N = 3072; g.K = 512; E.mode = pg8::EM_LORA; E.o0 = ws + WS_WDEC; E.o1 = ws + WS_BB; E.o2 = ws + WS_GBUF; E.f0 = PIN(I_W0); E.f1 = PIN(I_A0); return true;
    case 10: g.A = (const bf16*)(ws + WS_YRW); g.Bt = (const bf16*)(ws + WS_RWOT); g.M = MROWS; g.N = D; g.K = RWD; E.mode = pg8::EM_M1; E.o0 = ws + WS_T1; E.i0 = ws + WS_GATE; return true;
    case 11: g.A = (const bf16*)(ws + WS_Z); g.Bt = (const bf16*)(ws + WS_SSMOT); g.M = MROWS; g.N = D; g.K = D; E.mode = pg8::EM_M2; E.PERM = true; E.o0 = ws + WS_MERGED; E.i0 = ws + WS_GATE; E.i1 = ws + WS_T1; return true;
    case 12: g.A = (const bf16*)(ws + WS_MERGED); g.Bt = (const bf16*)(ws + WS_WOT); g.M = MROWS; g.N = D; g.K = D; E.mode = pg8::EM_RESID; E.o0 = ws + WS_PRE; E.i0 = ws + WS_XB; E.alpha = ALPHA; E.scale = 1.0f; return true;
    default: return false;
    }
}

#ifndef MK_XCD_BARRIER
#define MK_XCD_BARRIER 1
#endif
#define XB_TMO      128
#define XB_XCNT(j)  (256  + 64 * (j))
#define XB_XSUB(j)  (1280 + 64 * (j))
#define XB_XGEN(j)  (2304 + 64 * (j))
#define XB_TOP      3328
#define XB_TOPGEN   3392
#define XCD_BAR_WORDS 3456
#define XB_SPIN_CAP (1u << 18)

__device__ __forceinline__ unsigned xb_ld(unsigned* p)              { return __hip_atomic_load(p, __ATOMIC_RELAXED, __HIP_MEMORY_SCOPE_AGENT); }
__device__ __forceinline__ unsigned xb_add(unsigned* p, unsigned v) { return __hip_atomic_fetch_add(p, v, __ATOMIC_RELAXED, __HIP_MEMORY_SCOPE_AGENT); }
__device__ __forceinline__ unsigned xb_xcc_id() { return (unsigned)__builtin_amdgcn_s_getreg((3 << 11) | 20) & 0xFu; }
#define XB_SPIN(cond, bar) do { unsigned _sp = 0; while (cond) { __builtin_amdgcn_s_sleep(1); \
    if ((++_sp & 255u) == 0u) { if (xb_ld(&(bar)[XB_TMO])) break; if (_sp > XB_SPIN_CAP) { atomicAdd(&(bar)[XB_TMO], 1u); break; } } } } while (0)

struct XcdBarrier {
    unsigned* bar; unsigned x;
    volatile LAS unsigned* st;
};

__device__ __forceinline__ XcdBarrier xcd_barrier_post(unsigned* bar, volatile LAS unsigned* st) {
    XcdBarrier b; b.bar = bar; b.x = xb_xcc_id(); b.st = st;
    if (threadIdx.x == 0) (void)xb_add(&bar[XB_XCNT(b.x)], 1u);
    return b;
}
__device__ __forceinline__ void xcd_barrier_complete(unsigned* bar, unsigned x, unsigned& nloc, unsigned& nx) {
    const unsigned G = gridDim.x * gridDim.y * gridDim.z;
    unsigned sum, cnt, mine, sp = 0u;
    for (;;) {
        sum = 0u; cnt = 0u; mine = 0u;
#pragma unroll
        for (unsigned j = 0; j < 16; ++j) { const unsigned c = xb_ld(&bar[XB_XCNT(j)]); sum += c; cnt += (c > 0u) ? 1u : 0u; mine = (j == x) ? c : mine; }
        if (sum == G) break;
        __builtin_amdgcn_s_sleep(1);
        if ((++sp & 255u) == 0u) { if (xb_ld(&bar[XB_TMO])) break; if (sp > XB_SPIN_CAP) { atomicAdd(&bar[XB_TMO], 1u); break; } }
    }
    nloc = mine > 0u ? mine : 1u; nx = cnt > 0u ? cnt : 1u;
}

__device__ __forceinline__ void xcd_barrier(const XcdBarrier& b) {
    asm volatile("s_waitcnt vmcnt(0)" ::: "memory");
    __syncthreads();
    if (threadIdx.x == 0) {
        unsigned* bar = b.bar;
        __builtin_amdgcn_s_waitcnt(0);
        unsigned nloc = b.st[0], nx = b.st[1];
        if (nloc == 0u) { xcd_barrier_complete(bar, b.x, nloc, nx); b.st[0] = nloc; b.st[1] = nx; }
        const unsigned old = xb_add(&bar[XB_XSUB(b.x)], 1u);
        const unsigned gen = old / nloc;
        if (old + 1u == (gen + 1u) * nloc) {
            __builtin_amdgcn_fence(__ATOMIC_RELEASE, "agent");
            asm volatile("s_waitcnt vmcnt(0)" ::: "memory");
            const unsigned og = xb_add(&bar[XB_TOP], 1u);
            const unsigned tg = og / nx;
            if (og + 1u == (tg + 1u) * nx) xb_add(&bar[XB_TOPGEN], 1u);
            else XB_SPIN(xb_ld(&bar[XB_TOPGEN]) == tg, bar);
            __builtin_amdgcn_fence(__ATOMIC_ACQUIRE, "agent");
            xb_add(&bar[XB_XGEN(b.x)], 1u);
            asm volatile("s_waitcnt vmcnt(0)" ::: "memory");
        } else {
            XB_SPIN(xb_ld(&bar[XB_XGEN(b.x)]) == gen, bar);
            __builtin_amdgcn_fence(__ATOMIC_ACQUIRE, "agent");
            asm volatile("s_waitcnt vmcnt(0)" ::: "memory");
        }
    }
    __syncthreads();
}

template <int PH> __device__ __forceinline__ void run_gemm(const Params& p, const Ctx& c) {
    pg8::Gemm g; pg8::EpiGen E; setup_gemm(p, PH, g, E);
    pg8::StaticOrder S; S.init(g.M, g.N, (int)gridDim.x, (int)blockIdx.x);
    pg8::gemm_phase<pg8::EpiGen, pg8::StaticOrder, true, true>(c.lds, g, S, E);
}
__global__ void __launch_bounds__(512, 2) mega_fwd(Params p) {
    extern __shared__ __attribute__((aligned(16))) unsigned char lds_raw[];
    const int lo = p.ph_lo, hi = p.ph_hi;
#define MKCTX Ctx c; { int t_ = threadIdx.x; asm volatile("" : "+v"(t_)); c.tid = t_; c.lane = t_ & 63; c.wave = __builtin_amdgcn_readfirstlane(t_ >> 6); c.gw = blockIdx.x * 8 + c.wave; c.ngw = gridDim.x * 8; c.lds = (LAS unsigned char*)lds_raw; }
#define IN(k) (lo <= (k) && (k) < hi)
#if MK_XCD_BARRIER
    { volatile LAS unsigned* st = (volatile LAS unsigned*)((LAS unsigned char*)lds_raw + LDS_BYTES - 64); if (threadIdx.x < 2) st[threadIdx.x] = 0u; __syncthreads(); }
    const XcdBarrier xbar = xcd_barrier_post((unsigned*)p.ws, (volatile LAS unsigned*)((LAS unsigned char*)lds_raw + LDS_BYTES - 64));
#define SEAM(k) do { if (lo <= (k) && (k) + 1 < hi) { if ((k) == 0) cg::this_grid().sync(); else xcd_barrier(xbar); } } while (0)
#else
#define SEAM(k) do { if (lo <= (k) && (k) + 1 < hi) cg::this_grid().sync(); } while (0)
#endif
#ifndef PROBE_DOUBLE
#define PROBE_DOUBLE 0
#endif
#define PH(k, ...) do { if (IN(k)) { { MKCTX __VA_ARGS__ } if (((PROBE_DOUBLE >> (k)) & 1) != 0) { cg::this_grid().sync(); { MKCTX __VA_ARGS__ } } } SEAM(k); } while (0)
    PH(0, phase_convert_x(p, c);
        transpose_w(PIN(I_GU1), D, 2 * FF, (bf16*)(p.ws + WS_GUT), 2 * FF, MAP_GU, c);
        transpose_w(PIN(I_DN1), FF, D, (bf16*)(p.ws + WS_DNT), D, MAP_ID, c);
        transpose_w(PIN(I_RWO), RWD, D, (bf16*)(p.ws + WS_RWOT), D, MAP_ID, c);
        transpose_w(PIN(I_SSMO), D, D, (bf16*)(p.ws + WS_SSMOT), D, MAP_ID, c);
        transpose_w(PIN(I_WO), D, D, (bf16*)(p.ws + WS_WOT), D, MAP_ID, c);
        build_lorat(p, c););
    PH(1, run_gemm<1>(p, c););
    PH(2, run_gemm<2>(p, c););
    PH(3, phase_ln<false>(p, c, PIN(I_LN1G), PIN(I_LN1B)); transpose_w(PIN(I_WIN), D, 12768, (bf16*)(p.ws + WS_WINT), NINP, MAP_WIN, c););
    PH(4, run_gemm<4>(p, c););
    PH(5, phase_prep1(p, c););
    PH(6, run_gemm<6>(p, c););
    PH(7, phase_prep2(p, c););
    PH(8, phase_mixers(p, c););
    PH(9, phase_post(p, c););
    PH(10, run_gemm<10>(p, c););
    PH(11, run_gemm<11>(p, c););
    PH(12, run_gemm<12>(p, c););
    PH(13, phase_ln<false>(p, c, PIN(I_LN2G), PIN(I_LN2B)); transpose_w(PIN(I_GU2), D, 2 * FF, (bf16*)(p.ws + WS_GUT), 2 * FF, MAP_GU, c); transpose_w(PIN(I_DN2), FF, D, (bf16*)(p.ws + WS_DNT), D, MAP_ID, c););
    PH(14, run_gemm<14>(p, c););
    PH(15, run_gemm<15>(p, c););
    PH(16, phase_ln<true>(p, c, PIN(I_LN3G), PIN(I_LN3B)););
#undef PH
#undef IN
#undef MKCTX
#undef SEAM
}

extern "C" void kernel_launch(void* const* d_in, const int* in_sizes, int n_in, void* d_out, int out_size, void* d_ws, size_t ws_size, hipStream_t stream) {
    static int grid = 0;
    if (!grid) {
        if (n_in != N_IN || (size_t)out_size != O_END || ws_size < WS_END) { fprintf(stderr, "kernel_launch: unexpected shapes (n_in %d, out %d, ws %zu)\n", n_in, out_size, ws_size); grid = -1; return; }
        int dev = 0, cus = 0, per_cu = 0;
        hipGetDevice(&dev); hipDeviceGetAttribute(&cus, hipDeviceAttributeMultiprocessorCount, dev);
        hipFuncSetAttribute((const void*)mega_fwd, hipFuncAttributeMaxDynamicSharedMemorySize, LDS_BYTES);
        hipOccupancyMaxActiveBlocksPerMultiprocessor(&per_cu, (const void*)mega_fwd, 512, LDS_BYTES);
        if (per_cu < 1) { fprintf(stderr, "kernel_launch: occupancy query says %d blocks per CU\n", per_cu); per_cu = 1; }
        grid = cus;
    }
    if (grid < 0) return;
    if (hipMemsetAsync(d_ws, 0, 16384, stream) != hipSuccess) fprintf(stderr, "kernel_launch: memset failed\n");
    Params p{};
    for (int i = 0; i < N_IN; ++i) p.in[i] = (const float*)d_in[i];
    p.out = (float*)d_out; p.ws = (unsigned char*)d_ws;
#if MK_SINGLE_LAUNCH
    p.ph_lo = 0; p.ph_hi = NPHASE;
    void* args[] = {&p};
    hipError_t e = hipLaunchCooperativeKernel((const void*)mega_fwd, dim3(grid), dim3(512), args, LDS_BYTES, stream);
    if (e != hipSuccess) fprintf(stderr, "cooperative launch failed: %s (grid %d)\n", hipGetErrorString(e), grid);
#else
    for (int ph = 0; ph < NPHASE; ++ph) { p.ph_lo = ph; p.ph_hi = ph + 1; hipLaunchKernelGGL(mega_fwd, dim3(grid), dim3(512), LDS_BYTES, stream, p); }
#endif
}
```

Measured before the change: 2.870 ms.

## Precompute B/C conv once, prefetch SSD chunks, unroll RWKV scan by two

The B/C depthwise conv plus SiLU moves out of every SSD head unit into a new pass in phase 7, so each group's B and C are computed once rather than by every head in the group. The SSD unit now prefetches the next chunk's xBC, z and dt into registers while the current chunk computes. It writes y through an LDS staging tile with vectorized z-gated stores, reads C and B directly from the raw LDS tile, and packs its transposes. The RWKV scan is unrolled by two with explicit FMAs and ping-pong input registers, and the kernel disables packed fp32 ops. In exchange it uses more LDS per block, adds an extra global buffer write and read, and adds dry-run probe paths behind macros.

```diff
diff --git a/kernel.hip b/kernel.hip
--- a/kernel.hip
+++ b/kernel.hip
@@ -301,7 +301,7 @@
 constexpr int PRW_LD = 3584, Z_LD = 2048, XBC_LD = 3072, GATE_LD = 4096;
 constexpr float LN_EPS = 1e-5f, ALPHA = 1.189207115f  , GN_EPS = 64e-5f, RMS_EPS = 1e-5f;
 constexpr int NPHASE = 17;
-constexpr int LDS_BYTES = 147456;
+constexpr int LDS_BYTES = 163840;
 
 enum { I_XP = 0, I_XS, I_SSH, I_SWKV, I_SCONV, I_SSSM, I_META, I_GU1, I_DN1, I_LN1G, I_LN1B, I_WIN, I_BGATE, I_MU, I_W0, I_W2, I_A0, I_A2, I_G2, I_KK, I_KA, I_RK, I_GNW, I_GNB,
        I_CONVW, I_CONVB, I_DTB, I_ALOG, I_DSKIP, I_NORMW, I_RWO, I_SSMO, I_WO, I_LN2G, I_LN2B, I_GU2, I_DN2, I_LN3G, I_LN3B, N_IN };
@@ -512,6 +512,23 @@
 #undef SC_PUT
     }
 }
+struct ScanIn { f32x4 r0, r1, w0, w1, k0, k1, q0, q1, b0, b1; float v;
+    __device__ __forceinline__ void load(const LAS float* bR, const LAS float* bV, int i) { const LAS float* bp = bR + i * 64;
+        r0 = *(const LAS f32x4*)bp; r1 = *(const LAS f32x4*)(bp + 4); w0 = *(const LAS f32x4*)(bp + SC_CH * 64); w1 = *(const LAS f32x4*)(bp + SC_CH * 64 + 4);
+        k0 = *(const LAS f32x4*)(bp + 2 * SC_CH * 64); k1 = *(const LAS f32x4*)(bp + 2 * SC_CH * 64 + 4); q0 = *(const LAS f32x4*)(bp + 3 * SC_CH * 64); q1 = *(const LAS f32x4*)(bp + 3 * SC_CH * 64 + 4);
+        b0 = *(const LAS f32x4*)(bp + 4 * SC_CH * 64); b1 = *(const LAS f32x4*)(bp + 4 * SC_CH * 64 + 4); v = bV[i * 64]; } };
+__device__ __forceinline__ float scan_step(float (&S)[8], const ScanIn& x) {
+    float pa = S[0] * x.q0[0]; float pb = S[2] * x.q0[2]; pa = __builtin_fmaf(S[1], x.q0[1], pa); pb = __builtin_fmaf(S[3], x.q0[3], pb);
+    pa = __builtin_fmaf(S[4], x.q1[0], pa); pb = __builtin_fmaf(S[6], x.q1[2], pb); pa = __builtin_fmaf(S[5], x.q1[1], pa); pb = __builtin_fmaf(S[7], x.q1[3], pb);
+    const float sa = -dpp_sum8(pa + pb); const float cv = x.v;
+    S[0] = __builtin_fmaf(S[0], x.w0[0], __builtin_fmaf(sa, x.b0[0], cv * x.k0[0])); S[1] = __builtin_fmaf(S[1], x.w0[1], __builtin_fmaf(sa, x.b0[1], cv * x.k0[1]));
+    S[2] = __builtin_fmaf(S[2], x.w0[2], __builtin_fmaf(sa, x.b0[2], cv * x.k0[2])); S[3] = __builtin_fmaf(S[3], x.w0[3], __builtin_fmaf(sa, x.b0[3], cv * x.k0[3]));
+    S[4] = __builtin_fmaf(S[4], x.w1[0], __builtin_fmaf(sa, x.b1[0], cv * x.k1[0])); S[5] = __builtin_fmaf(S[5], x.w1[1], __builtin_fmaf(sa, x.b1[1], cv * x.k1[1]));
+    S[6] = __builtin_fmaf(S[6], x.w1[2], __builtin_fmaf(sa, x.b1[2], cv * x.k1[2])); S[7] = __builtin_fmaf(S[7], x.w1[3], __builtin_fmaf(sa, x.b1[3], cv * x.k1[3]));
+    float ya = S[0] * x.r0[0]; float yb = S[2] * x.r0[2]; ya = __builtin_fmaf(S[1], x.r0[1], ya); yb = __builtin_fmaf(S[3], x.r0[3], yb);
+    ya = __builtin_fmaf(S[4], x.r1[0], ya); yb = __builtin_fmaf(S[6], x.r1[2], yb); ya = __builtin_fmaf(S[5], x.r1[1], ya); yb = __builtin_fmaf(S[7], x.r1[3], yb);
+    return dpp_sum8(ya + yb);
+}
 __device__ __forceinline__ void rwkv_scan_unit(const Params& p, const Ctx& c, int s, int h, int hf) {
     const bool prompt = s < NB; const int row_base = prompt ? s * LP + PADR : MP + (s - NB) * SS; const int T = prompt ? TP : SS;
     const int nch = (T + SC_CH - 1) / SC_CH;
@@ -531,24 +548,16 @@
         const int t0 = cix * SC_CH; const int steps = (T - t0) < SC_CH ? (T - t0) : SC_CH;
         if (!comp) { if (cix + 1 < nch) { const int t1 = t0 + SC_CH; scan_stage(p, c, nxt, row_base + t1, h, (T - t1) < SC_CH ? (T - t1) : SC_CH, c.tid - 256); } }
         else {
-            const LAS float* bR = cur + ks * 8;
-            f32x4 r0, r1, w0, w1, k0, k1, q0, q1, b0, b1; float vv;
-#define SC_LOAD(i) do { const LAS float* bp = bR + (i) * 64; r0 = *(const LAS f32x4*)bp; r1 = *(const LAS f32x4*)(bp + 4); w0 = *(const LAS f32x4*)(bp + SC_CH * 64); w1 = *(const LAS f32x4*)(bp + SC_CH * 64 + 4); \
-        k0 = *(const LAS f32x4*)(bp + 2 * SC_CH * 64); k1 = *(const LAS f32x4*)(bp + 2 * SC_CH * 64 + 4); q0 = *(const LAS f32x4*)(bp + 3 * SC_CH * 64); q1 = *(const LAS f32x4*)(bp + 3 * SC_CH * 64 + 4); \
-        b0 = *(const LAS f32x4*)(bp + 4 * SC_CH * 64); b1 = *(const LAS f32x4*)(bp + 4 * SC_CH * 64 + 4); vv = cur[5 * SC_CH * 64 + (i) * 64 + vrow]; } while (0)
-            SC_LOAD(0);
-            for (int i = 0; i < steps; ++i) {
-                const f32x4 cr0 = r0, cr1 = r1, cw0 = w0, cw1 = w1, ck0 = k0, ck1 = k1, cq0 = q0, cq1 = q1, cb0 = b0, cb1 = b1; const float cv = vv;
-                const int in = (i + 1 < steps) ? i + 1 : i; SC_LOAD(in);
-                float pa = S[0] * cq0[0] + S[1] * cq0[1], pb = S[2] * cq0[2] + S[3] * cq0[3]; pa += S[4] * cq1[0] + S[5] * cq1[1]; pb += S[6] * cq1[2] + S[7] * cq1[3];
-                const float sa = -dpp_sum8(pa + pb);
-                S[0] = S[0] * cw0[0] + (sa * cb0[0] + cv * ck0[0]); S[1] = S[1] * cw0[1] + (sa * cb0[1] + cv * ck0[1]); S[2] = S[2] * cw0[2] + (sa * cb0[2] + cv * ck0[2]); S[3] = S[3] * cw0[3] + (sa * cb0[3] + cv * ck0[3]);
-                S[4] = S[4] * cw1[0] + (sa * cb1[0] + cv * ck1[0]); S[5] = S[5] * cw1[1] + (sa * cb1[1] + cv * ck1[1]); S[6] = S[6] * cw1[2] + (sa * cb1[2] + cv * ck1[2]); S[7] = S[7] * cw1[3] + (sa * cb1[3] + cv * ck1[3]);
-                float ya = S[0] * cr0[0] + S[1] * cr0[1], yb = S[2] * cr0[2] + S[3] * cr0[3]; ya += S[4] * cr1[0] + S[5] * cr1[1]; yb += S[6] * cr1[2] + S[7] * cr1[3];
-                const float y = dpp_sum8(ya + yb);
-                if (ks == 0) yout[(size_t)(row_base + t0 + i) * RWD + h * 64 + vrow] = y;
+            const LAS float* bR = cur + ks * 8; const LAS float* bV = cur + 5 * SC_CH * 64 + vrow;
+            ScanIn A, B; A.load(bR, bV, 0);
+            for (int i = 0; i < steps; i += 2) {
+                B.load(bR, bV, i + 1);
+                const float y0 = scan_step(S, A);
+                if (ks == 0) yout[(size_t)(row_base + t0 + i) * RWD + h * 64 + vrow] = y0;
+                A.load(bR, bV, (i + 2 < steps) ? i + 2 : i);
+                const float y1 = scan_step(S, B);
+                if (ks == 0) yout[(size_t)(row_base + t0 + i + 1) * RWD + h * 64 + vrow] = y1;
             }
-#undef SC_LOAD
         }
         __syncthreads();
     }
@@ -556,23 +565,62 @@
         *(f32x4*)so = (f32x4){S[0], S[1], S[2], S[3]}; *(f32x4*)(so + 4) = (f32x4){S[4], S[5], S[6], S[7]}; }
 }
 
-constexpr int SD_RAW = 0, SD_G = 0, SD_CM = 43008, SD_BM = 60416, SD_HB = 77824, SD_BT = 95232, SD_XT = 113664, SD_XD = 122880, SD_XC = 132096, SD_DT = 141312, SD_ACS = 141568;
-constexpr int RAW_LD = 320, CM_LD = 136, BT_LD = 72, XT_LD = 72;
+__device__ __forceinline__ void phase_bcconv(const Params& p, const Ctx& c) {
+    const bf16* XBC = (const bf16*)(p.ws + WS_XBC); bf16* BCC = (bf16*)(p.ws + WS_YRW);
+    const int c8 = (c.tid & 127) * 8, ch = 2048 + c8; const float* convw = PIN(I_CONVW); const float* convb = PIN(I_CONVB);
+    f32x4 wa[4], wb[4];
+#pragma unroll
+    for (int k = 0; k < 4; ++k) { wa[k] = *(const f32x4*)(convw + k * CONVD + ch); wb[k] = *(const f32x4*)(convw + k * CONVD + ch + 4); }
+    const f32x4 ba = *(const f32x4*)(convb + ch), bb = *(const f32x4*)(convb + ch + 4);
+    for (int row = blockIdx.x * 4 + (c.tid >> 7); row < MROWS; row += gridDim.x * 4) {
+        u32x4 o = (u32x4){0u, 0u, 0u, 0u};
+        if (!row_is_pad(row)) {
+            const bool prompt = row < MP; const int q = prompt ? (row % LP) - PADR : (row - MP) & 15;
+            f32x4 a0 = ba, a1 = bb;
+#pragma unroll
+            for (int k = 0; k < 4; ++k) { const int qq = q - 3 + k; f32x4 v0 = (f32x4){0.f, 0.f, 0.f, 0.f}, v1 = v0;
+                if (qq >= 0) { const u32x4 w = *(const u32x4*)(XBC + (size_t)(row - 3 + k) * XBC_LD + ch); v0 = (f32x4){bflo(w.x), bfhi(w.x), bflo(w.y), bfhi(w.y)}; v1 = (f32x4){bflo(w.z), bfhi(w.z), bflo(w[3]), bfhi(w[3])}; }
+                else if (!prompt) { const float* hs = PIN(I_SCONV) + ((size_t)((row - MP) >> 4) * 3 + (3 + qq)) * CONVD + ch; v0 = *(const f32x4*)hs; v1 = *(const f32x4*)(hs + 4);
+                    v0 = (f32x4){bf2f((bf16)(pk2(v0[0], 0.f) & 0xffffu)), bf2f((bf16)(pk2(v0[1], 0.f) & 0xffffu)), bf2f((bf16)(pk2(v0[2], 0.f) & 0xffffu)), bf2f((bf16)(pk2(v0[3], 0.f) & 0xffffu))};
+                    v1 = (f32x4){bf2f((bf16)(pk2(v1[0], 0.f) & 0xffffu)), bf2f((bf16)(pk2(v1[1], 0.f) & 0xffffu)), bf2f((bf16)(pk2(v1[2], 0.f) & 0xffffu)), bf2f((bf16)(pk2(v1[3], 0.f) & 0xffffu))}; }
+                a0 += v0 * wa[k]; a1 += v1 * wb[k]; }
+            o.x = pk2(silu_(a0[0]), silu_(a0[1])); o.y = pk2(silu_(a0[2]), silu_(a0[3])); o.z = pk2(silu_(a1[0]), silu_(a1[1])); o[3] = pk2(silu_(a1[2]), silu_(a1[3]));
+        }
+        *(u32x4*)(BCC + (size_t)row * 1024 + c8) = o;
+    }
+}
+constexpr int SD_RAW = 0, SD_HB = 44032, SD_BT = 61440, SD_XT = 79872, SD_XD = 89088, SD_XC = 98304, SD_YT = 107520, SD_G = 124928, SD_DT = 134144, SD_ACS = 134400, SD_WT = 134656;
+constexpr int RAW_LD = 328, CM_LD = 136, BT_LD = 72, XT_LD = 72, YT_LD = 68;
 __device__ __forceinline__ f32x4 mfma16(bf16x8 a, bf16x8 b, f32x4 c) { return __builtin_amdgcn_mfma_f32_16x16x32_bf16(a, b, c, 0, 0, 0); }
-__device__ __forceinline__ void ssd_unit(const Params& p, const Ctx& c, int s, int hd) {
+__device__ __forceinline__ void ssd_fetch(const Params& p, bool prompt, int s, int row_base, int cix, int hd, int g, int tid, u32x4 (&pre)[6], u32x4& zpre, float& dtraw) {
+    const bf16* XBC = (const bf16*)(p.ws + WS_XBC); const bf16* BCC = (const bf16*)(p.ws + WS_YRW);
+    asm volatile("" : "+v"(tid));
+#pragma unroll
+    for (int i = 0; i < 6; ++i) { const int idx = tid + 512 * i; u32x4 v = (u32x4){0u, 0u, 0u, 0u};
+        if (idx < 67 * 40) { const int rr = idx / 40, cc = idx - rr * 40; const int q = cix * 64 + rr - 3;
+            if (cc < 8) { const int col = hd * 64 + cc * 8;
+                if (prompt) { if (q >= PADR) v = *(const u32x4*)(XBC + (size_t)(row_base + q) * XBC_LD + col); }
+                else { if (q >= 0 && q < SS) v = *(const u32x4*)(XBC + (size_t)(row_base + q) * XBC_LD + col);
+                       else if (q < 0) { const float* hs = PIN(I_SCONV) + ((size_t)(s - NB) * 3 + (3 + q)) * CONVD + col; const f32x4 a = *(const f32x4*)hs, b = *(const f32x4*)(hs + 4);
+                           v.x = pk2(a[0], a[1]); v.y = pk2(a[2], a[3]); v.z = pk2(b[0], b[1]); v[3] = pk2(b[2], b[3]); } } }
+            else { const int col = cc < 24 ? g * 128 + (cc - 8) * 8 : 512 + g * 128 + (cc - 24) * 8;
+                if (prompt ? (q >= PADR) : (q >= 0 && q < SS)) v = *(const u32x4*)(BCC + (size_t)(row_base + q) * 1024 + col); } }
+        pre[i] = v; }
+    { const int t = tid >> 3, c8 = (tid & 7) * 8, q = cix * 64 + t; zpre = (u32x4){0u, 0u, 0u, 0u};
+      if (prompt || q < SS) zpre = *(const u32x4*)((const bf16*)(p.ws + WS_Z) + (size_t)(row_base + q) * Z_LD + hd * 64 + c8); }
+    { const int q = cix * 64 + (tid & 63); const bool valid = prompt ? (q >= PADR) : (q < SS); dtraw = 0.f;
+      if (tid < 64 && valid) dtraw = bf2f(((const bf16*)(p.ws + WS_PRW))[(size_t)(row_base + q) * PRW_LD + SHC + hd]); }
+}
+__device__ __forceinline__ void ssd_unit(const Params& p, const Ctx& c, int s, int hd, bool dry = false) {
     const bool prompt = s < NB; const int row_base = prompt ? s * LP : MP + (s - NB) * SS; const int nchunks = prompt ? LP / 64 : 1; const int g = hd >> 3;
     const int tid = c.tid, lane = c.lane, w = c.wave, fr = lane & 15, fq = lane >> 4;
-    const bf16* XBC = (const bf16*)(p.ws + WS_XBC); const bf16* PRW = (const bf16*)(p.ws + WS_PRW); bf16* Z = (bf16*)(p.ws + WS_Z);
-    LAS bf16* RAW = (LAS bf16*)(c.lds + SD_RAW); LAS bf16* Gm = (LAS bf16*)(c.lds + SD_G); LAS bf16* CM = (LAS bf16*)(c.lds + SD_CM); LAS bf16* BM = (LAS bf16*)(c.lds + SD_BM); LAS bf16* HB = (LAS bf16*)(c.lds + SD_HB);
+    LAS bf16* RAW = (LAS bf16*)(c.lds + SD_RAW); LAS bf16* Gm = (LAS bf16*)(c.lds + SD_G); LAS bf16* HB = (LAS bf16*)(c.lds + SD_HB);
     LAS bf16* BT = (LAS bf16*)(c.lds + SD_BT); LAS bf16* XT = (LAS bf16*)(c.lds + SD_XT); LAS bf16* XD = (LAS bf16*)(c.lds + SD_XD); LAS bf16* XC = (LAS bf16*)(c.lds + SD_XC);
-    LAS float* DT = (LAS float*)(c.lds + SD_DT); LAS float* ACS = (LAS float*)(c.lds + SD_ACS);
-    const float* convw = PIN(I_CONVW); const float* convb = PIN(I_CONVB);
-    const int xp = tid & 63, xch = hd * 64 + xp; float xw[4], xb = convb[xch];
-#pragma unroll
-    for (int i = 0; i < 4; ++i) xw[i] = convw[i * CONVD + xch];
-    const int bn = tid & 127, bch = 2048 + g * 128 + bn, cch = 2560 + g * 128 + bn; float bw[4], cw[4], bb = convb[bch], cb = convb[cch];
-#pragma unroll
-    for (int i = 0; i < 4; ++i) { bw[i] = convw[i * CONVD + bch]; cw[i] = convw[i * CONVD + cch]; }
+    LAS float* YT = (LAS float*)(c.lds + SD_YT); LAS float* DT = (LAS float*)(c.lds + SD_DT); LAS float* ACS = (LAS float*)(c.lds + SD_ACS); LAS float* WT = (LAS float*)(c.lds + SD_WT);
+    const int bpair = tid & 63, xpair = tid & 31;
+    __syncthreads();
+    if (tid < 64) { const float* convw = PIN(I_CONVW); const float* convb = PIN(I_CONVB); const int ch = hd * 64 + tid;
+        *(LAS f32x4*)(WT + tid * 8) = (f32x4){convw[ch], convw[CONVD + ch], convw[2 * CONVD + ch], convw[3 * CONVD + ch]}; WT[tid * 8 + 4] = convb[ch]; }
     const float dtb = PIN(I_DTB)[hd], aneg = -__expf(PIN(I_ALOG)[hd]), dsk = PIN(I_DSKIP)[hd];
     const int hpt = w & 3, hnt0 = (w >> 2) * 4;
     f32x4 hacc[4];
@@ -584,49 +632,66 @@
 #pragma unroll
             for (int r = 0; r < 4; ++r) hacc[j][r] = st[(size_t)(hpt * 16 + fq * 4 + r) * 128 + (hnt0 + j) * 16 + fr]; }
     const int yit = w >> 1, ypt0 = (w & 1) * 2;
-    __syncthreads();
-    for (int cix = 0; cix < nchunks; ++cix) {
-        for (int idx = tid; idx < 67 * 40; idx += 512) { const int rr = idx / 40, cc = idx - rr * 40; const int q = cix * 64 + rr - 3;
-            const int col = cc < 8 ? hd * 64 + cc * 8 : (cc < 24 ? 2048 + g * 128 + (cc - 8) * 8 : 2560 + g * 128 + (cc - 24) * 8);
-            u32x4 v = (u32x4){0u, 0u, 0u, 0u};
-            if (prompt) { if (q >= PADR) v = *(const u32x4*)(XBC + (size_t)(row_base + q) * XBC_LD + col); }
-            else { if (q >= 0 && q < SS) v = *(const u32x4*)(XBC + (size_t)(row_base + q) * XBC_LD + col);
-                   else if (q < 0) { const float* hs = PIN(I_SCONV) + ((size_t)(s - NB) * 3 + (3 + q)) * CONVD + col; const f32x4 a = *(const f32x4*)hs, b = *(const f32x4*)(hs + 4);
-                       v.x = pk2(a[0], a[1]); v.y = pk2(a[2], a[3]); v.z = pk2(b[0], b[1]); v.w = pk2(b[2], b[3]); } }
-            *(LAS u32x4*)(RAW + rr * RAW_LD + cc * 8) = v; }
-        if (w == 0) { const int q = cix * 64 + lane; const bool valid = prompt ? (q >= PADR) : (q < SS);
-            float dtv = 0.f; if (valid) dtv = softplus_(bf2f(PRW[(size_t)(row_base + q) * PRW_LD + SHC + hd]) + dtb);
-            float a = dtv * aneg;
-#pragma unroll
-            for (int o = 1; o < 64; o <<= 1) { const float t = __shfl_up(a, o); if (lane >= o) a += t; }
-            DT[lane] = dtv; ACS[lane] = a; }
-#pragma unroll
-        for (int j = 0; j < 4; ++j)
-#pragma unroll
-            for (int r = 0; r < 4; ++r) HB[(hpt * 16 + fq * 4 + r) * CM_LD + (hnt0 + j) * 16 + fr] = (bf16)(pk2(hacc[j][r], 0.f) & 0xffffu);
+    u32x4 pre[6], zpre, zcur = (u32x4){0u, 0u, 0u, 0u}; float dtraw;
+    ssd_fetch(p, prompt, s, row_base, 0, hd, g, tid, pre, zpre, dtraw);
+    for (int cix = 0; cix <= nchunks; ++cix) {
+        if (cix < nchunks) {
+            { int tl = tid; asm volatile("" : "+v"(tl));
+#pragma unroll
+              for (int i = 0; i < 6; ++i) { const int idx = tl + 512 * i; if (idx < 67 * 40) { const int rr = idx / 40, cc = idx - rr * 40; *(LAS u32x4*)(RAW + rr * RAW_LD + cc * 8) = pre[i]; } } }
+            if (w == 0) { const int q = cix * 64 + lane; const bool valid = prompt ? (q >= PADR) : (q < SS);
+                const float dtv = valid ? softplus_(dtraw + dtb) : 0.f; float a = dtv * aneg;
+#pragma unroll
+                for (int o = 1; o < 64; o <<= 1) { const float t = __shfl_up(a, o); if (lane >= o) a += t; }
+                DT[lane] = dtv; ACS[lane] = a; }
+#pragma unroll
+            for (int j = 0; j < 4; ++j)
+#pragma unroll
+                for (int r = 0; r < 4; ++r) HB[(hpt * 16 + fq * 4 + r) * CM_LD + (hnt0 + j) * 16 + fr] = (bf16)(pk2(hacc[j][r], 0.f) & 0xffffu);
+        }
+        if (cix > 0) { const int t = tid >> 3, c8 = (tid & 7) * 8, q = (cix - 1) * 64 + t;
+          if ((prompt || q < SS) && !dry) { const f32x4 y0 = *(const LAS f32x4*)(YT + t * YT_LD + c8), y1 = *(const LAS f32x4*)(YT + t * YT_LD + c8 + 4); const u32x4 xc = *(const LAS u32x4*)(XC + t * XT_LD + c8);
+              u32x4 o; o.x = pk2((y0[0] + bflo(xc.x) * dsk) * bflo(zcur.x), (y0[1] + bfhi(xc.x) * dsk) * bfhi(zcur.x)); o.y = pk2((y0[2] + bflo(xc.y) * dsk) * bflo(zcur.y), (y0[3] + bfhi(xc.y) * dsk) * bfhi(zcur.y));
+              o.z = pk2((y1[0] + bflo(xc.z) * dsk) * bflo(zcur.z), (y1[1] + bfhi(xc.z) * dsk) * bfhi(zcur.z)); o[3] = pk2((y1[2] + bflo(xc[3]) * dsk) * bflo(zcur[3]), (y1[3] + bfhi(xc[3]) * dsk) * bfhi(zcur[3]));
+              *(u32x4*)((bf16*)(p.ws + WS_Z) + (size_t)(row_base + q) * Z_LD + hd * 64 + c8) = o; } }
+        if (cix == nchunks) break;
+        zcur = zpre;
+        if (cix + 1 < nchunks) ssd_fetch(p, prompt, s, row_base, cix + 1, hd, g, tid, pre, zpre, dtraw);
         __syncthreads();
         const float acs_end = ACS[63];
-#pragma unroll 2
-        for (int i = 0; i < 8; ++i) { const int t = (tid >> 6) + 8 * i; const int q = cix * 64 + t; const bool valid = prompt ? (q >= PADR) : (q < SS);
-            float a = xb;
-#pragma unroll
-            for (int k = 0; k < 4; ++k) a += bf2f(RAW[(t + k) * RAW_LD + xp]) * xw[k];
-            a = valid ? silu_(a) : 0.f; const float xdt = a * DT[t];
-            XC[t * XT_LD + xp] = (bf16)(pk2(a, 0.f) & 0xffffu); XT[xp * XT_LD + t] = (bf16)(pk2(xdt, 0.f) & 0xffffu); XD[xp * XT_LD + t] = (bf16)(pk2(xdt * __expf(acs_end - ACS[t]), 0.f) & 0xffffu); }
-#pragma unroll 2
-        for (int i = 0; i < 16; ++i) { const int t = (tid >> 7) + 4 * i; const int q = cix * 64 + t; const bool valid = prompt ? (q >= PADR) : (q < SS);
-            float a = bb, b = cb;
-#pragma unroll
-            for (int k = 0; k < 4; ++k) { a += bf2f(RAW[(t + k) * RAW_LD + 64 + bn]) * bw[k]; b += bf2f(RAW[(t + k) * RAW_LD + 192 + bn]) * cw[k]; }
-            a = valid ? silu_(a) : 0.f; b = valid ? silu_(b) : 0.f;
-            const bf16 ab = (bf16)(pk2(a, 0.f) & 0xffffu); BM[t * CM_LD + bn] = ab; BT[bn * BT_LD + t] = ab; CM[t * CM_LD + bn] = (bf16)(pk2(b, 0.f) & 0xffffu); }
+        { const int t0 = 8 * w;
+          unsigned t0w[4], t1w[4];
+#pragma unroll
+          for (int tt = 0; tt < 8; ++tt) { const unsigned bp = *(const LAS unsigned*)(RAW + (t0 + tt + 3) * RAW_LD + 64 + 2 * bpair);
+              if (tt & 1) { t0w[tt >> 1] |= bp << 16; t1w[tt >> 1] |= bp & 0xffff0000u; } else { t0w[tt >> 1] = bp & 0xffffu; t1w[tt >> 1] = bp >> 16; } }
+          *(LAS u32x4*)(BT + (2 * bpair) * BT_LD + t0) = (u32x4){t0w[0], t0w[1], t0w[2], t0w[3]}; *(LAS u32x4*)(BT + (2 * bpair + 1) * BT_LD + t0) = (u32x4){t1w[0], t1w[1], t1w[2], t1w[3]}; }
+        { const int t0 = 4 * (tid >> 5);
+          unsigned rx[7];
+#pragma unroll
+          for (int j = 0; j < 7; ++j) rx[j] = *(const LAS unsigned*)(RAW + (t0 + j) * RAW_LD + 2 * xpair);
+          const f32x4 w0 = *(const LAS f32x4*)(WT + (2 * xpair) * 8), w1 = *(const LAS f32x4*)(WT + (2 * xpair + 1) * 8); const float bi0 = WT[(2 * xpair) * 8 + 4], bi1 = WT[(2 * xpair + 1) * 8 + 4];
+          const f32x4 dta = *(const LAS f32x4*)(DT + t0), aca = *(const LAS f32x4*)(ACS + t0);
+          unsigned xt0[2], xt1[2], xd0[2], xd1[2];
+#pragma unroll
+          for (int tt = 0; tt < 4; ++tt) { const int q = cix * 64 + t0 + tt; const bool valid = prompt ? (q >= PADR) : (q < SS);
+              float x0 = bi0, x1 = bi1;
+#pragma unroll
+              for (int k = 0; k < 4; ++k) { x0 += bflo(rx[tt + k]) * w0[k]; x1 += bfhi(rx[tt + k]) * w1[k]; }
+              x0 = valid ? silu_(x0) : 0.f; x1 = valid ? silu_(x1) : 0.f;
+              *(LAS unsigned*)(XC + (t0 + tt) * XT_LD + 2 * xpair) = pk2(x0, x1);
+              const float dtt = dta[tt], dec = __expf(acs_end - aca[tt]);
+              const unsigned xp = pk2(x0 * dtt, x1 * dtt), xq = pk2(x0 * dtt * dec, x1 * dtt * dec);
+              if (tt & 1) { xt0[tt >> 1] |= xp << 16; xt1[tt >> 1] |= xp & 0xffff0000u; xd0[tt >> 1] |= xq << 16; xd1[tt >> 1] |= xq & 0xffff0000u; }
+              else { xt0[tt >> 1] = xp & 0xffffu; xt1[tt >> 1] = xp >> 16; xd0[tt >> 1] = xq & 0xffffu; xd1[tt >> 1] = xq >> 16; } }
+          *(LAS u32x2*)(XT + (2 * xpair) * XT_LD + t0) = (u32x2){xt0[0], xt0[1]}; *(LAS u32x2*)(XT + (2 * xpair + 1) * XT_LD + t0) = (u32x2){xt1[0], xt1[1]};
+          *(LAS u32x2*)(XD + (2 * xpair) * XT_LD + t0) = (u32x2){xd0[0], xd0[1]}; *(LAS u32x2*)(XD + (2 * xpair + 1) * XT_LD + t0) = (u32x2){xd1[0], xd1[1]}; }
         __syncthreads();
         f32x4 yacc[2];
         { f32x4 cbacc[2] = {(f32x4){0.f, 0.f, 0.f, 0.f}, (f32x4){0.f, 0.f, 0.f, 0.f}}; yacc[0] = cbacc[0]; yacc[1] = cbacc[0];
 #pragma unroll
-          for (int kk = 0; kk < 4; ++kk) { const bf16x8 af = *(const LAS bf16x8*)(CM + (yit * 16 + fr) * CM_LD + kk * 32 + fq * 8);
-#pragma unroll
-              for (int j = 0; j < 2; ++j) { const bf16x8 bfm = *(const LAS bf16x8*)(BM + ((ypt0 + j) * 16 + fr) * CM_LD + kk * 32 + fq * 8); cbacc[j] = mfma16(af, bfm, cbacc[j]);
+          for (int kk = 0; kk < 4; ++kk) { const bf16x8 af = *(const LAS bf16x8*)(RAW + (yit * 16 + fr + 3) * RAW_LD + 192 + kk * 32 + fq * 8);
+#pragma unroll
+              for (int j = 0; j < 2; ++j) { const bf16x8 bfm = *(const LAS bf16x8*)(RAW + ((ypt0 + j) * 16 + fr + 3) * RAW_LD + 64 + kk * 32 + fq * 8); cbacc[j] = mfma16(af, bfm, cbacc[j]);
                   const bf16x8 hf = *(const LAS bf16x8*)(HB + ((ypt0 + j) * 16 + fr) * CM_LD + kk * 32 + fq * 8); yacc[j] = mfma16(af, hf, yacc[j]); } }
 #pragma unroll
           for (int j = 0; j < 2; ++j)
@@ -649,31 +714,37 @@
 #pragma unroll
         for (int j = 0; j < 2; ++j)
 #pragma unroll
-            for (int r = 0; r < 4; ++r) { const int i = yit * 16 + fq * 4 + r, pp = (ypt0 + j) * 16 + fr; const int q = cix * 64 + i;
-                if (prompt || q < SS) { bf16* zp = Z + (size_t)(row_base + q) * Z_LD + hd * 64 + pp;
-                    const float yv = (yacc[j][r] + bf2f(XC[i * XT_LD + pp]) * dsk) * bf2f(*zp); *zp = (bf16)(pk2(yv, 0.f) & 0xffffu); } }
+            for (int r = 0; r < 4; ++r) YT[(yit * 16 + fq * 4 + r) * YT_LD + (ypt0 + j) * 16 + fr] = yacc[j][r];
         __syncthreads();
     }
-    { float* so = p.out + (prompt ? O_PSSM + ((size_t)s * SSMH + hd) * 64 * 128 : O_SSSM + ((size_t)(s - NB) * SSMH + hd) * 64 * 128);
+    if (!dry) { float* so = p.out + (prompt ? O_PSSM + ((size_t)s * SSMH + hd) * 64 * 128 : O_SSSM + ((size_t)(s - NB) * SSMH + hd) * 64 * 128);
 #pragma unroll
       for (int j = 0; j < 4; ++j)
 #pragma unroll
           for (int r = 0; r < 4; ++r) so[(size_t)(hpt * 16 + fq * 4 + r) * 128 + (hnt0 + j) * 16 + fr] = hacc[j][r]; }
 }
 __device__ __forceinline__ void phase_mixers(const Params& p, const Ctx& c) {
-    for (int u = blockIdx.x; u < 1280; u += gridDim.x) {
+#if defined(PROBE_SCAN2)
+    constexpr int NUNITS = 1408;
+#elif defined(PROBE_SSD2)
+    constexpr int NUNITS = 1536;
+#else
+    constexpr int NUNITS = 1280;
+#endif
+    for (int u0 = blockIdx.x; u0 < NUNITS; u0 += gridDim.x) {
+        int u = u0; bool dry = false; if (u >= 1280) { u -= 1280; dry = true; }
+#if defined(PROBE_SSD2)
+        if (dry && u < 128) continue;
+#endif
         int kind, s, h, hf = 0;
         if (u < 128) { kind = 0; s = (u >> 1) / RWH; h = (u >> 1) % RWH; hf = u & 1; }
         else if (u < 256) { kind = 1; s = (u - 128) / SSMH; h = (u - 128) % SSMH; }
         else if (u < 768) { const int v = u - 256; kind = 0; s = NB + (v >> 1) / RWH; h = (v >> 1) % RWH; hf = v & 1; }
         else { const int v = u - 768; kind = 1; s = NB + v / SSMH; h = v % SSMH; }
-#if defined(PROBE_SCAN2)
-        for (int rep_ = 0; rep_ < (kind == 0 ? 2 : 1); ++rep_)
-#endif
 #if defined(PROBE_NOSSD)
         if (kind == 0)
 #endif
-        { if (kind == 0) rwkv_scan_unit(p, c, s, h, hf); else ssd_unit(p, c, s, h); }
+        { if (kind == 0) rwkv_scan_unit(p, c, s, h, hf); else ssd_unit(p, c, s, h, dry); }
     }
 }
 
@@ -768,7 +839,7 @@
     pg8::StaticOrder S; S.init(g.M, g.N, (int)gridDim.x, (int)blockIdx.x);
     pg8::gemm_phase<pg8::EpiGen, pg8::StaticOrder, true, true>(c.lds, g, S, E);
 }
-__global__ void __launch_bounds__(512, 2) mega_fwd(Params p) {
+__global__ void __launch_bounds__(512, 2) __attribute__((target("no-packed-fp32-ops"))) mega_fwd(Params p) {
     extern __shared__ __attribute__((aligned(16))) unsigned char lds_raw[];
     const int lo = p.ph_lo, hi = p.ph_hi;
 #define MKCTX Ctx c; { int t_ = threadIdx.x; asm volatile("" : "+v"(t_)); c.tid = t_; c.lane = t_ & 63; c.wave = __builtin_amdgcn_readfirstlane(t_ >> 6); c.gw = blockIdx.x * 8 + c.wave; c.ngw = gridDim.x * 8; c.lds = (LAS unsigned char*)lds_raw; }
@@ -797,7 +868,7 @@
     PH(4, run_gemm<4>(p, c););
     PH(5, phase_prep1(p, c););
     PH(6, run_gemm<6>(p, c););
-    PH(7, phase_prep2(p, c););
+    PH(7, phase_prep2(p, c); phase_bcconv(p, c););
     PH(8, phase_mixers(p, c););
     PH(9, phase_post(p, c););
     PH(10, run_gemm<10>(p, c););
```

Result: faster. 2.699 ms (-6.0%).
